# Performance work log

Measured on AMD Instinct MI355X. Metric: run time of the kernel, lower is better.

The kernel has to match this reference:

```python
"""Hybrid decoder trunk: 4 pre-RMSNorm residual layers plus a final RMSNorm.

Even layers (0, 2) run two token mixers as parallel head groups behind ONE
combined input projection and ONE output projection:
  A: causal sliding-window GQA (window 128) with learned per-head sinks.
  B: causal dilated sliding-window attention. Each head uses the LongNet mixture
     (128,1), (512,4), (2048,16). Keys are gathered by stride, and the three
     outputs are merged with weights given by their softmax denominators.
Odd layers (1, 3) run C: multi-head latent attention (DeepSeek-V3 style) with a
low-rank compressed KV and a decoupled rotary key.
Every branch is widened Mamba-style: the input projection also emits a SiLU
gate of the branch width, which multiplies the branch output before the output
projection. A and B get a T5 relative-position bias from one table that is
shared by all layers. C uses its own decoupled RoPE.

Inputs : x (BATCH, SEQ, D_MODEL) float32, positions (BATCH, SEQ) int32, weights.
Output : (BATCH, SEQ, D_MODEL)
"""
import math
import jax, jax.numpy as jnp
from jax import lax
import numpy as np

D_MODEL = 1024
BATCH = 4
SEQ = 4096
DEPTH = 4

HEAD_DIM = 64
BLOCK = 128
A_HEADS = 8
A_KV_HEADS = 2
A_WINDOW = 128
B_HEADS = 8
B_CONFIGS = ((128, 1), (512, 4), (2048, 16))
NUM_BUCKETS = 32
MAX_DISTANCE = 2048
C_HEADS = 16
C_Q_RANK = 256
C_KV_RANK = 128
C_NOPE = 64
C_ROPE = 32
C_V = 64
ROPE_THETA = 10000.0
EPS = 1e-6

A_WIDTH = A_HEADS * HEAD_DIM
A_KV_WIDTH = A_KV_HEADS * HEAD_DIM
B_WIDTH = B_HEADS * HEAD_DIM
AB_WIDTH = A_WIDTH + B_WIDTH
AB_IN = A_WIDTH + 2 * A_KV_WIDTH + 3 * B_WIDTH + AB_WIDTH
C_WIDTH = C_HEADS * C_V
C_IN = C_Q_RANK + C_KV_RANK + C_ROPE + C_WIDTH
N_AB = (DEPTH + 1) // 2
N_C = DEPTH // 2


def rmsnorm(x, w):
    xf = x.astype(jnp.float32)
    y = xf * lax.rsqrt(jnp.mean(xf * xf, axis=-1, keepdims=True) + EPS)
    return (y * w.astype(jnp.float32)).astype(x.dtype)


def t5_bucket(dist):
    """Causal T5 bucket of a non-negative token distance."""
    max_exact = NUM_BUCKETS // 2
    d = jnp.maximum(dist, 1).astype(jnp.float32)
    large = max_exact + (jnp.log(d / max_exact) / math.log(MAX_DISTANCE / max_exact)
                         * (NUM_BUCKETS - max_exact)).astype(jnp.int32)
    large = jnp.minimum(large, NUM_BUCKETS - 1)
    return jnp.where(dist < max_exact, dist, large)


def band_bias(rel_bias_h, dilation, window):
    """Bias (H, Q, 2Q) and in-band mask (Q, 2Q) for a query block vs [prev, cur] key blocks.
    Distances are in strided units. The bias uses the true token distance (x dilation)."""
    i = jnp.arange(BLOCK)[:, None]
    j = jnp.arange(2 * BLOCK)[None, :]
    dist = i + BLOCK - j
    in_band = (dist >= 0) & (dist <= window)
    bucket = t5_bucket(jnp.maximum(dist, 0) * dilation)
    bias = jnp.transpose(rel_bias_h[bucket].astype(jnp.float32), (2, 0, 1))
    return bias, in_band


def banded_attention(q, k, v, bias, in_band, sink=None):
    """Causal sliding-window attention over banded blocks (window <= BLOCK).
    q: (N, L, Hq, dh); k, v: (N, L, Hkv, dh); bias: (Hq, Q, 2Q); sink: (Hq,) or None.
    Returns o (N, L, Hq, dh) and the log of the softmax denominator, lse (N, L, Hq)."""
    n, length, hq, dh = q.shape
    hkv = k.shape[2]
    g = hq // hkv
    nb = -(-length // BLOCK)
    padw = ((0, 0), (0, nb * BLOCK - length), (0, 0), (0, 0))
    qb = jnp.pad(q, padw).reshape(n, nb, BLOCK, hkv, g, dh)
    kb = jnp.pad(k, padw).reshape(n, nb, BLOCK, hkv, dh)
    vb = jnp.pad(v, padw).reshape(n, nb, BLOCK, hkv, dh)

    def with_prev(t):
        prev = jnp.pad(t, ((0, 0), (1, 0), (0, 0), (0, 0), (0, 0)))[:, :-1]
        return jnp.concatenate([prev, t], axis=2)

    kk, vv = with_prev(kb), with_prev(vb)
    s = jnp.einsum('nbqhgd,nbkhd->nbhgqk', qb, kk).astype(jnp.float32) * (dh ** -0.5)
    s = s + bias.reshape(hkv, g, BLOCK, 2 * BLOCK)
    kpos = (jnp.arange(nb)[:, None] - 1) * BLOCK + jnp.arange(2 * BLOCK)[None, :]
    mask = in_band[None] & (kpos >= 0)[:, None, :]
    s = jnp.where(mask[None, :, None, None], s, -jnp.inf)
    m = jnp.max(s, axis=-1, keepdims=True)
    if sink is not None:
        sk = sink.astype(jnp.float32).reshape(1, 1, hkv, g, 1, 1)
        m = jnp.maximum(m, sk)
    p = jnp.exp(s - m)
    denom = jnp.sum(p, axis=-1, keepdims=True)
    if sink is not None:
        denom = denom + jnp.exp(sk - m)
    o = jnp.einsum('nbhgqk,nbkhd->nbqhgd', (p / denom).astype(v.dtype), vv)
    o = o.reshape(n, nb * BLOCK, hq, dh)[:, :length]
    lse = (m + jnp.log(denom))[..., 0]
    lse = jnp.transpose(lse, (0, 1, 4, 2, 3)).reshape(n, nb * BLOCK, hq)[:, :length]
    return o, lse


def to_strided(t, d):
    """(B, S, ...) -> (B*d, ceil(S/d), ...): gather each residue class mod d by stride."""
    b, s = t.shape[:2]
    sp = -(-s // d) * d
    t = jnp.pad(t, ((0, 0), (0, sp - s)) + ((0, 0),) * (t.ndim - 2))
    t = jnp.moveaxis(t.reshape((b, sp // d, d) + t.shape[2:]), 2, 1)
    return t.reshape((b * d, sp // d) + t.shape[3:])


def from_strided(t, b, s, d):
    length = t.shape[1]
    t = jnp.moveaxis(t.reshape((b, d, length) + t.shape[2:]), 1, 2)
    return t.reshape((b, length * d) + t.shape[3:])[:, :s]


def swa_dilated_layer(h, w_in, sinks, w_out, rel_bias):
    """Even layer: A (sliding GQA + sinks) and B (dilated mixture) as parallel head groups."""
    b, s, _ = h.shape
    splits = list(np.cumsum([A_WIDTH, A_KV_WIDTH, A_KV_WIDTH, B_WIDTH, B_WIDTH, B_WIDTH]))
    qa, ka, va, qb, kb, vb, z = jnp.split(h @ w_in, splits, axis=-1)
    qa = qa.reshape(b, s, A_HEADS, HEAD_DIM)
    ka = ka.reshape(b, s, A_KV_HEADS, HEAD_DIM)
    va = va.reshape(b, s, A_KV_HEADS, HEAD_DIM)
    qb, kb, vb = (t.reshape(b, s, B_HEADS, HEAD_DIM) for t in (qb, kb, vb))

    bias_a, band_a = band_bias(rel_bias[:, :A_HEADS], 1, A_WINDOW)
    oa, _ = banded_attention(qa, ka, va, bias_a, band_a, sinks)

    outs, lses = [], []
    for window, dil in B_CONFIGS:
        bias_b, band_b = band_bias(rel_bias[:, A_HEADS:], dil, window // dil)
        o, lse = banded_attention(to_strided(qb, dil), to_strided(kb, dil),
                                  to_strided(vb, dil), bias_b, band_b)
        outs.append(from_strided(o, b, s, dil))
        lses.append(from_strided(lse, b, s, dil))
    wts = jax.nn.softmax(jnp.stack(lses), axis=0)
    ob = jnp.sum(wts[..., None] * jnp.stack(outs).astype(jnp.float32), axis=0).astype(h.dtype)

    o = jnp.concatenate([oa.reshape(b, s, A_WIDTH), ob.reshape(b, s, B_WIDTH)], axis=-1)
    return (o * jax.nn.silu(z)) @ w_out


def rope(t, cos, sin):
    half = t.shape[-1] // 2
    t1, t2 = t[..., :half], t[..., half:]
    return jnp.concatenate([t1 * cos - t2 * sin, t1 * sin + t2 * cos], axis=-1).astype(t.dtype)


def mla_layer(h, positions, w_in, q_norm, w_qb, kv_norm, w_kvb, w_out):
    """Odd layer: multi-head latent attention with a decoupled rotary key, gated."""
    b, s, _ = h.shape
    splits = list(np.cumsum([C_Q_RANK, C_KV_RANK, C_ROPE]))
    c_q, c_kv, k_pe, z = jnp.split(h @ w_in, splits, axis=-1)
    q = (rmsnorm(c_q, q_norm) @ w_qb).reshape(b, s, C_HEADS, C_NOPE + C_ROPE)
    q_nope, q_pe = q[..., :C_NOPE], q[..., C_NOPE:]
    kv = (rmsnorm(c_kv, kv_norm) @ w_kvb).reshape(b, s, C_HEADS, C_NOPE + C_V)
    k_nope, v = kv[..., :C_NOPE], kv[..., C_NOPE:]

    inv_freq = ROPE_THETA ** (-jnp.arange(0, C_ROPE, 2, dtype=jnp.float32) / C_ROPE)
    ang = positions.astype(jnp.float32)[..., None] * inv_freq
    cos, sin = jnp.cos(ang)[:, :, None], jnp.sin(ang)[:, :, None]
    q_pe = rope(q_pe, cos, sin)
    k_pe = rope(k_pe[:, :, None], cos, sin)[:, :, 0]

    scale = (C_NOPE + C_ROPE) ** -0.5
    nb = s // BLOCK
    kpos = jnp.arange(s)

    def to_blocks(t):
        return jnp.moveaxis(t.reshape((b, nb, BLOCK) + t.shape[2:]), 1, 0)

    def attend_block(args):
        qn, qp, blk = args
        sc = (jnp.einsum('bqhd,bkhd->bhqk', qn, k_nope)
              + jnp.einsum('bqhr,bkr->bhqk', qp, k_pe)).astype(jnp.float32) * scale
        qpos = blk * BLOCK + jnp.arange(BLOCK)
        sc = jnp.where(kpos[None, :] <= qpos[:, None], sc, -jnp.inf)
        p = jax.nn.softmax(sc, axis=-1).astype(v.dtype)
        return jnp.einsum('bhqk,bkhd->bqhd', p, v)

    o = lax.map(attend_block, (to_blocks(q_nope), to_blocks(q_pe), jnp.arange(nb)))
    o = jnp.moveaxis(o, 0, 1).reshape(b, s, C_WIDTH)
    return (o * jax.nn.silu(z)) @ w_out


def setup_inputs(seed: int = 0) -> dict:
    key = jax.random.key(seed)
    ks = jax.random.split(key, 16)
    f32 = jnp.float32

    def dense(k, shape):
        return jax.random.normal(k, shape, f32) * shape[-2] ** -0.5

    def gain(k, shape):
        return 1.0 + 0.02 * jax.random.normal(k, shape, f32)

    return {
        "x": jax.random.normal(ks[0], (BATCH, SEQ, D_MODEL), f32),
        "positions": jnp.tile(jnp.arange(SEQ, dtype=jnp.int32)[None, :], (BATCH, 1)),
        "norm_w": gain(ks[1], (DEPTH, D_MODEL)),
        "rel_bias": 0.5 * jax.random.normal(ks[2], (NUM_BUCKETS, A_HEADS + B_HEADS), f32),
        "ab_w_in": dense(ks[3], (N_AB, D_MODEL, AB_IN)),
        "ab_sinks": jax.random.normal(ks[4], (N_AB, A_HEADS), f32),
        "ab_w_out": dense(ks[5], (N_AB, AB_WIDTH, D_MODEL)),
        "c_w_in": dense(ks[6], (N_C, D_MODEL, C_IN)),
        "c_q_norm": gain(ks[7], (N_C, C_Q_RANK)),
        "c_w_qb": dense(ks[8], (N_C, C_Q_RANK, C_HEADS * (C_NOPE + C_ROPE))),
        "c_kv_norm": gain(ks[9], (N_C, C_KV_RANK)),
        "c_w_kvb": dense(ks[10], (N_C, C_KV_RANK, C_HEADS * (C_NOPE + C_V))),
        "c_w_out": dense(ks[11], (N_C, C_WIDTH, D_MODEL)),
        "final_norm": gain(ks[12], (D_MODEL,)),
    }


def reference(x, positions, norm_w, rel_bias, ab_w_in, ab_sinks, ab_w_out,
              c_w_in, c_q_norm, c_w_qb, c_kv_norm, c_w_kvb, c_w_out, final_norm):
    for layer in range(DEPTH):
        h = rmsnorm(x, norm_w[layer])
        i = layer // 2
        if layer % 2 == 0:
            y = swa_dilated_layer(h, ab_w_in[i], ab_sinks[i], ab_w_out[i], rel_bias)
        else:
            y = mla_layer(h, positions, c_w_in[i], c_q_norm[i], c_w_qb[i],
                          c_kv_norm[i], c_w_kvb[i], c_w_out[i])
        x = x + y
    return rmsnorm(x, final_norm)
```

## Files before the change

kernel.hip:

```cpp
#include <hip/hip_runtime.h>
#include <cstdio>
#include <cstdint>

#ifndef FAST_GEMM
#define FAST_GEMM 1
#endif
#ifndef FAST_MLA
#define FAST_MLA 1
#endif
#ifndef MLA_V2
#define MLA_V2 1
#endif
#ifndef FAST_BAND
#define FAST_BAND 1
#endif

#if defined(PROBE_KIND)
#define PROBE_DRY_REPS(K_, CALL) do { if ((K_) == PROBE_KIND) { for (int rep_ = 0; rep_ < PROBE_N; ++rep_) { CALL; __syncthreads(); } } } while (0)
#define PROBE_REPS(K_, COND) (((K_) == PROBE_KIND && (COND)) ? 1 + PROBE_N : 1)
#else
#define PROBE_DRY_REPS(K_, CALL) do { } while (0)
#define PROBE_REPS(K_, COND) 1
#endif

constexpr int NB = 4, S = 4096, T = NB * S, DM = 1024;
constexpr int AB_IN = 3328, QKV_W = 2304;
constexpr int C_IN = 1440, C_INP = 1536;
constexpr float EPS = 1e-6f;
constexpr float LOG2E = 1.4426950408889634f;
constexpr float CQ_AB = 0.125f * LOG2E;
constexpr float CQ_C = 0.10206207261596577f * LOG2E;

constexpr size_t MiB = 1u << 20;
constexpr size_t WS_CTL = 0;
constexpr size_t WS_FCNT = 32768;
constexpr size_t WS_SSQ = 1 * MiB;
constexpr size_t WS_SSQQ = 2 * MiB;
constexpr size_t WS_SSQKV = 2 * MiB + 256 * 1024;
constexpr size_t WS_ROPE = 3 * MiB;
constexpr size_t WS_BT = 5 * MiB;
constexpr size_t WS_W = 6 * MiB;
constexpr size_t W_ABIN = WS_W;
constexpr size_t W_ABOUT = W_ABIN + 2 * (size_t)AB_IN * DM * 2;
constexpr size_t W_CIN = W_ABOUT + 2 * (size_t)DM * DM * 2;
constexpr size_t W_CQB = W_CIN + 2 * (size_t)C_INP * DM * 2;
constexpr size_t W_CKVB = W_CQB + 2 * (size_t)1536 * 256 * 2;
constexpr size_t W_COUT = W_CKVB + 2 * (size_t)2048 * 128 * 2;
constexpr size_t W_END = W_COUT + 2 * (size_t)DM * DM * 2;
static_assert(W_END <= 38 * MiB, "weights");
constexpr size_t WS_XB = 38 * MiB;
constexpr size_t WS_G = 70 * MiB;
constexpr size_t WS_R = 102 * MiB;
constexpr size_t WS_QKV = WS_R;
constexpr size_t WS_OC = WS_R + 72 * MiB;
constexpr size_t WS_LSE = WS_OC + 48 * MiB;
constexpr size_t WS_CQ = WS_R;
constexpr size_t WS_CKV = WS_R + 8 * MiB;
constexpr size_t WS_KPE = WS_R + 12 * MiB;
constexpr size_t WS_Q = WS_R + 13 * MiB;
constexpr size_t WS_K = WS_Q + 48 * MiB;
constexpr size_t WS_V = WS_K + 32 * MiB;
constexpr size_t WS_END = WS_V + 32 * MiB;
static_assert(WS_END <= 256 * MiB, "workspace");

typedef unsigned short bf16_t;
typedef short bf16x8 __attribute__((ext_vector_type(8)));
typedef float f32x4 __attribute__((ext_vector_type(4)));
typedef float f32x2 __attribute__((ext_vector_type(2)));
typedef unsigned u32x4 __attribute__((ext_vector_type(4)));
typedef unsigned u32x2 __attribute__((ext_vector_type(2)));
typedef __bf16 bf16x2_t __attribute__((ext_vector_type(2)));
#define LAS __attribute__((address_space(3)))

__device__ __forceinline__ unsigned pk2(float lo, float hi) { f32x2 v = {lo, hi}; bf16x2_t b = __builtin_convertvector(v, bf16x2_t); return __builtin_bit_cast(unsigned, b); }
__device__ __forceinline__ float bflo(unsigned w) { return __uint_as_float(w << 16); }
__device__ __forceinline__ float bfhi(unsigned w) { return __uint_as_float(w & 0xffff0000u); }
__device__ __forceinline__ float bf2f(bf16_t h) { return __uint_as_float((unsigned)h << 16); }
__device__ __forceinline__ float silu_f(float v) { return v / (1.f + __expf(-v)); }
__device__ __forceinline__ float dot8(bf16x8 a, bf16x8 b, float acc) {
    const u32x4 ua = __builtin_bit_cast(u32x4, a), ub = __builtin_bit_cast(u32x4, b);
#pragma unroll
    for (int i = 0; i < 4; ++i) { acc = fmaf(bflo(ua[i]), bflo(ub[i]), acc); acc = fmaf(bfhi(ua[i]), bfhi(ub[i]), acc); }
    return acc;
}
__device__ __forceinline__ int lane_id() { unsigned z = 0u; asm volatile("" : "+v"(z)); return (int)__builtin_amdgcn_mbcnt_hi(~0u, __builtin_amdgcn_mbcnt_lo(~0u, z)); }
__device__ __forceinline__ float wave_sum(float v) {
#pragma unroll
    for (int o = 1; o < 64; o <<= 1) v += __shfl_xor(v, o);
    return v;
}

constexpr int BM = 256, NXCD = 8, WGM = 8;
struct Unit { int pm, pn; };
struct Gemm { const bf16_t* A; const bf16_t* Bt; int M, N, K, pad; };
struct StaticOrder {
    int nM, nN, nwg, G, c;
    __device__ void init(int M, int N, int G_, int c_) { nM = M / BM; nN = N / BM; nwg = nM * nN; G = G_; c = c_; }
    __device__ bool next(int i, Unit& u) const {
        const long L = (long)i * G + c; if (L >= nwg) return false;
        int wgid = (int)L; { const int q = nwg / NXCD, r = nwg % NXCD, xcd = wgid % NXCD, off = wgid / NXCD; wgid = (xcd < r ? xcd * (q + 1) : r * (q + 1) + (xcd - r) * q) + off; }
        const int nig = WGM * nN, gid = wgid / nig, fm = gid * WGM, gsz = (nM - fm) < WGM ? (nM - fm) : WGM;
        u.pm = fm + ((wgid % nig) % gsz); u.pn = (wgid % nig) / gsz; return true;
    }
    __device__ __forceinline__ void a_ready(const Unit&) const {}
    __device__ __forceinline__ void done(const Unit&) const {}
};

struct ListOrder {
    int first, cnt, nN;
    __device__ bool next(int i, Unit& u) const { if (i >= cnt) return false; const int L = first + i; u.pm = L / nN; u.pn = L - u.pm * nN; return true; }
    __device__ __forceinline__ void a_ready(const Unit&) const {}
    __device__ __forceinline__ void done(const Unit&) const {}
};

__device__ __forceinline__ float rowscale16(const float* ssq, int row) {
    const f32x4* p = (const f32x4*)(ssq + (size_t)row * 16);
    const f32x4 a = p[0], b = p[1], c = p[2], d = p[3];
    const float s = ((a.x + a.y) + (a.z + a.w)) + ((b.x + b.y) + (b.z + b.w)) + ((c.x + c.y) + (c.z + c.w)) + ((d.x + d.y) + (d.z + d.w));
    return rsqrtf(s * (1.f / 1024.f) + EPS);
}
__device__ __forceinline__ float rowscale4(const float* ssq, int row, float inv_n) {
    const f32x4 a = *(const f32x4*)(ssq + (size_t)row * 4);
    return rsqrtf(((a.x + a.y) + (a.z + a.w)) * inv_n + EPS);
}

__device__ __forceinline__ void load_rowscales16(const float* ssq, int row0  , int fq, float mul, float (&rs)[2][4]) {
    f32x4 v[2][4];
#pragma unroll
    for (int ai = 0; ai < 2; ++ai)
#pragma unroll
        for (int m = 0; m < 4; ++m) v[ai][m] = *(const f32x4*)(ssq + (size_t)(row0 + ai * 128 + m * 16) * 16 + 4 * fq);
#pragma unroll
    for (int ai = 0; ai < 2; ++ai)
#pragma unroll
        for (int m = 0; m < 4; ++m) {
            float t = (v[ai][m][0] + v[ai][m][1]) + (v[ai][m][2] + v[ai][m][3]);
            t += __shfl_xor(t, 16); t += __shfl_xor(t, 32);
            rs[ai][m] = rsqrtf(t * (1.f / 1024.f) + EPS) * mul;
        }
}
__device__ __forceinline__ void load_rowscales4(const float* ssq, int row0, float inv_n, float mul, float (&rs)[2][4]) {
    f32x4 v[2][4];
#pragma unroll
    for (int ai = 0; ai < 2; ++ai)
#pragma unroll
        for (int m = 0; m < 4; ++m) v[ai][m] = *(const f32x4*)(ssq + (size_t)(row0 + ai * 128 + m * 16) * 4);
#pragma unroll
    for (int ai = 0; ai < 2; ++ai)
#pragma unroll
        for (int m = 0; m < 4; ++m) rs[ai][m] = rsqrtf(((v[ai][m][0] + v[ai][m][1]) + (v[ai][m][2] + v[ai][m][3])) * inv_n + EPS) * mul;
}

__device__ __forceinline__ void lds_rowscales(const LAS float* rst, int wr, int fr, float mul, float (&rs)[2][4]) {
#pragma unroll
    for (int ai = 0; ai < 2; ++ai)
#pragma unroll
        for (int m = 0; m < 4; ++m) rs[ai][m] = rst[wr * 64 + fr + ai * 128 + m * 16] * mul;
}
struct EpiABin {
    static constexpr bool PERM = true, AFTER_DRAIN = false;
    bf16_t* QKV; bf16_t* G; const float* ssq;
    static constexpr int RS_KIND = 16; __device__ __forceinline__ const float* rs_ptr() const { return ssq; } __device__ __forceinline__ float rs_inv() const { return 1.f / 1024.f; }
    template <bool LRS = false>
    __device__ __forceinline__ void operator()(const f32x4 (&acc)[2][2][4][2], const Unit& u, int wr, int wc, int fr, int fq, const LAS float* rst = nullptr) const {
        const int pn = u.pn;
        const int mode = (pn >= 9) ? 2 : ((pn < 2 || pn == 3 || pn == 4) ? 1 : 0);
        const int row0 = u.pm * BM + wr * 64 + fr;
        float rs[2][4]; if (LRS) lds_rowscales(rst, wr, fr, mode == 1 ? CQ_AB : 1.f, rs); else load_rowscales16(ssq, row0, fq, mode == 1 ? CQ_AB : 1.f, rs);
#pragma unroll
        for (int ai = 0; ai < 2; ++ai)
#pragma unroll
            for (int m = 0; m < 4; ++m) {
                const int row = row0 + ai * 128 + m * 16;
#pragma unroll
                for (int bj = 0; bj < 2; ++bj) {
                    f32x4 v0 = acc[ai][bj][m][0] * rs[ai][m], v1 = acc[ai][bj][m][1] * rs[ai][m];
                    if (mode == 2) {
#pragma unroll
                        for (int e = 0; e < 4; ++e) { v0[e] = silu_f(v0[e]); v1[e] = silu_f(v1[e]); }
                    }
                    const int col = pn * BM + bj * 128 + wc * 32 + 8 * fq;
                    u32x4 w; w.x = pk2(v0[0], v0[1]); w.y = pk2(v0[2], v0[3]); w.z = pk2(v1[0], v1[1]); w.w = pk2(v1[2], v1[3]);
                    if (mode == 2) *(u32x4*)(G + (size_t)row * DM + (col - QKV_W)) = w;
                    else *(u32x4*)(QKV + (size_t)row * QKV_W + col) = w;
                }
            }
    }
};
struct EpiABinHalf {
    static constexpr bool PERM = true, AFTER_DRAIN = false;
    bf16_t* G; const float* ssq; int colofs, pad;
    static constexpr int RS_KIND = 16; __device__ __forceinline__ const float* rs_ptr() const { return ssq; } __device__ __forceinline__ float rs_inv() const { return 1.f / 1024.f; }
    template <bool LRS = false>
    __device__ __forceinline__ void operator()(const f32x4 (&acc)[2][2][4][2], const Unit& u, int wr, int wc, int fr, int fq, const LAS float* rst = nullptr) const {
        const int row0 = u.pm * BM + wr * 64 + fr;
        float rs[2][4]; if (LRS) lds_rowscales(rst, wr, fr, 1.f, rs); else load_rowscales16(ssq, row0, fq, 1.f, rs);
#pragma unroll
        for (int ai = 0; ai < 2; ++ai)
#pragma unroll
            for (int m = 0; m < 4; ++m) {
                const int row = row0 + ai * 128 + m * 16;
                f32x4 v0 = acc[ai][0][m][0] * rs[ai][m], v1 = acc[ai][0][m][1] * rs[ai][m];
#pragma unroll
                for (int e = 0; e < 4; ++e) { v0[e] = silu_f(v0[e]); v1[e] = silu_f(v1[e]); }
                u32x4 w; w.x = pk2(v0[0], v0[1]); w.y = pk2(v0[2], v0[3]); w.z = pk2(v1[0], v1[1]); w.w = pk2(v1[2], v1[3]);
                *(u32x4*)(G + (size_t)row * DM + (12 * BM - QKV_W) + colofs + wc * 32 + 8 * fq) = w;
            }
    }
};
constexpr int XLP = 4096;
typedef float f32x2v __attribute__((ext_vector_type(2)));
__device__ __forceinline__ unsigned pk4_bf8(float a0, float a1, float a2, float a3) {
    int w = __builtin_amdgcn_cvt_pk_bf8_f32(a0, a1, 0, false); w = __builtin_amdgcn_cvt_pk_bf8_f32(a2, a3, w, true); return (unsigned)w;
}
__device__ __forceinline__ void split_hilo(const f32x4& x0, const f32x4& x1, u32x4& hi, u32x2& lo) {
    hi.x = pk2(x0[0], x0[1]); hi.y = pk2(x0[2], x0[3]); hi.z = pk2(x1[0], x1[1]); hi.w = pk2(x1[2], x1[3]);
    lo.x = pk4_bf8(x0[0] - bflo(hi.x), x0[1] - bfhi(hi.x), x0[2] - bflo(hi.y), x0[3] - bfhi(hi.y));
    lo.y = pk4_bf8(x1[0] - bflo(hi.z), x1[1] - bfhi(hi.z), x1[2] - bflo(hi.w), x1[3] - bfhi(hi.w));
}
__device__ __forceinline__ void join_hilo(const u32x4& hi, const u32x2& lo, f32x4& x0, f32x4& x1) {
    const f32x2v a = __builtin_amdgcn_cvt_pk_f32_bf8((int)lo.x, false), b = __builtin_amdgcn_cvt_pk_f32_bf8((int)lo.x, true);
    const f32x2v c = __builtin_amdgcn_cvt_pk_f32_bf8((int)lo.y, false), d = __builtin_amdgcn_cvt_pk_f32_bf8((int)lo.y, true);
    x0[0] = bflo(hi.x) + a.x; x0[1] = bfhi(hi.x) + a.y; x0[2] = bflo(hi.y) + b.x; x0[3] = bfhi(hi.y) + b.y;
    x1[0] = bflo(hi.z) + c.x; x1[1] = bfhi(hi.z) + c.y; x1[2] = bflo(hi.w) + d.x; x1[3] = bfhi(hi.w) + d.y;
}
struct EpiOut {
    static constexpr bool PERM = true, AFTER_DRAIN = false;
    bf16_t* XB; unsigned char* XL; float* ssq;
    static constexpr int RS_KIND = 0; __device__ __forceinline__ const float* rs_ptr() const { return nullptr; } __device__ __forceinline__ float rs_inv() const { return 0.f; }
    template <bool LRS = false>
    __device__ __forceinline__ void operator()(const f32x4 (&acc)[2][2][4][2], const Unit& u, int wr, int wc, int fr, int fq, const LAS float* rst = nullptr) const {
        const int row0 = u.pm * BM + wr * 64 + fr, col0 = u.pn * BM + wc * 32 + 8 * fq;
#pragma unroll
        for (int ai = 0; ai < 2; ++ai) {
            u32x4 bh[4][2]; u32x2 bl[4][2];
#pragma unroll
            for (int m = 0; m < 4; ++m)
#pragma unroll
                for (int bj = 0; bj < 2; ++bj) {
                    const size_t r = (size_t)(row0 + ai * 128 + m * 16);
                    bh[m][bj] = *(const u32x4*)(XB + r * DM + col0 + bj * 128); bl[m][bj] = *(const u32x2*)(XL + r * XLP + col0 + bj * 128);
                }
            asm volatile("" ::: "memory");
#pragma unroll
            for (int m = 0; m < 4; ++m) {
                const size_t r = (size_t)(row0 + ai * 128 + m * 16);
                float ss = 0.f;
#pragma unroll
                for (int bj = 0; bj < 2; ++bj) {
                    f32x4 x0, x1; join_hilo(bh[m][bj], bl[m][bj], x0, x1);
                    x0 += acc[ai][bj][m][0]; x1 += acc[ai][bj][m][1];
                    u32x4 hi; u32x2 lo; split_hilo(x0, x1, hi, lo);
                    *(u32x4*)(XB + r * DM + col0 + bj * 128) = hi; *(u32x2*)(XL + r * XLP + col0 + bj * 128) = lo;
                    ss += ((x0[0] * x0[0] + x0[1] * x0[1]) + (x0[2] * x0[2] + x0[3] * x0[3])) + ((x1[0] * x1[0] + x1[1] * x1[1]) + (x1[2] * x1[2] + x1[3] * x1[3]));
                }
                ss += __shfl_xor(ss, 16); ss += __shfl_xor(ss, 32);
                if (fq == 0) ssq[r * 16 + u.pn * 4 + wc] = ss;
            }
            asm volatile("" ::: "memory");
        }
    }
};
struct EpiOutFin {
    static constexpr bool PERM = true, AFTER_DRAIN = true;
    const bf16_t* XB; const unsigned char* XL; float* out; float* ssq; unsigned* cnt; const float* fw;
    static constexpr int RS_KIND = 0; __device__ __forceinline__ const float* rs_ptr() const { return nullptr; } __device__ __forceinline__ float rs_inv() const { return 0.f; }
    __device__ __forceinline__ void fused(f32x4 (&acc)[2][2][4][2], const Unit& u, int wr, int wc, int fr, int fq, LAS unsigned char* lds, int wid, int lane) const {
        const int row0 = u.pm * BM + wr * 64 + fr, col0 = u.pn * BM + wc * 32 + 8 * fq;
#pragma unroll
        for (int ai = 0; ai < 2; ++ai) {
            u32x4 bh[4][2]; u32x2 bl[4][2];
#pragma unroll
            for (int m = 0; m < 4; ++m)
#pragma unroll
                for (int bj = 0; bj < 2; ++bj) {
                    const size_t r = (size_t)(row0 + ai * 128 + m * 16);
                    bh[m][bj] = *(const u32x4*)(XB + r * DM + col0 + bj * 128); bl[m][bj] = *(const u32x2*)(XL + r * XLP + col0 + bj * 128);
                }
            asm volatile("" ::: "memory");
#pragma unroll
            for (int m = 0; m < 4; ++m) {
                float ss = 0.f;
#pragma unroll
                for (int bj = 0; bj < 2; ++bj) {
                    f32x4 x0, x1; join_hilo(bh[m][bj], bl[m][bj], x0, x1);
                    x0 += acc[ai][bj][m][0]; x1 += acc[ai][bj][m][1];
                    acc[ai][bj][m][0] = x0; acc[ai][bj][m][1] = x1;
                    ss += ((x0[0] * x0[0] + x0[1] * x0[1]) + (x0[2] * x0[2] + x0[3] * x0[3])) + ((x1[0] * x1[0] + x1[1] * x1[1]) + (x1[2] * x1[2] + x1[3] * x1[3]));
                }
                ss += __shfl_xor(ss, 16); ss += __shfl_xor(ss, 32);
                if (fq == 0) __hip_atomic_store(ssq + (size_t)(row0 + ai * 128 + m * 16) * 16 + u.pn * 4 + wc, ss, __ATOMIC_RELAXED, __HIP_MEMORY_SCOPE_AGENT);
            }
            asm volatile("" ::: "memory");
        }
        f32x4 wv[2][2];
#pragma unroll
        for (int bj = 0; bj < 2; ++bj)
#pragma unroll
            for (int n = 0; n < 2; ++n) wv[bj][n] = *(const f32x4*)(fw + col0 + bj * 128 + n * 4);
        asm volatile("s_waitcnt vmcnt(0)" ::: "memory");
        __builtin_amdgcn_s_barrier(); asm volatile("" ::: "memory");
        if (wid == 0) {
            if (lane == 0) {
                __hip_atomic_fetch_add(cnt + 64 * u.pm, 1u, __ATOMIC_RELAXED, __HIP_MEMORY_SCOPE_AGENT);
                unsigned sp = 0;
                while (__hip_atomic_load(cnt + 64 * u.pm, __ATOMIC_RELAXED, __HIP_MEMORY_SCOPE_AGENT) < 4u) { __builtin_amdgcn_s_sleep(2); if (++sp > (1u << 22)) break; }
                __builtin_amdgcn_fence(__ATOMIC_ACQUIRE, "agent");
            }
        }
        asm volatile("s_waitcnt vmcnt(0) lgkmcnt(0)" ::: "memory");
        __builtin_amdgcn_s_barrier(); asm volatile("" ::: "memory");
        f32x4 pv[2][4];
#pragma unroll
        for (int ai = 0; ai < 2; ++ai)
#pragma unroll
            for (int m = 0; m < 4; ++m) {
                const float* sp_ = ssq + (size_t)(row0 + ai * 128 + m * 16) * 16 + 4 * fq;
#pragma unroll
                for (int e = 0; e < 4; ++e) pv[ai][m][e] = __hip_atomic_load(sp_ + e, __ATOMIC_RELAXED, __HIP_MEMORY_SCOPE_AGENT);
            }
#pragma unroll
        for (int ai = 0; ai < 2; ++ai)
#pragma unroll
            for (int m = 0; m < 4; ++m) {
                float t = (pv[ai][m][0] + pv[ai][m][1]) + (pv[ai][m][2] + pv[ai][m][3]);
                t += __shfl_xor(t, 16); t += __shfl_xor(t, 32);
                const float rs = rsqrtf(t * (1.f / 1024.f) + EPS);
#pragma unroll
                for (int bj = 0; bj < 2; ++bj)
#pragma unroll
                    for (int n = 0; n < 2; ++n)
                        *(f32x4*)(out + (size_t)(row0 + ai * 128 + m * 16) * DM + col0 + bj * 128 + n * 4) = acc[ai][bj][m][n] * rs * wv[bj][n];
            }
    }
};
struct EpiCin {
    static constexpr bool PERM = false, AFTER_DRAIN = false;
    bf16_t* CQ; bf16_t* CKV; bf16_t* KPE; bf16_t* G; const float* ssq; float* ssqq; float* ssqkv; const float* rope; int pn_off, pad;
    static constexpr int RS_KIND = 16; __device__ __forceinline__ const float* rs_ptr() const { return ssq; } __device__ __forceinline__ float rs_inv() const { return 1.f / 1024.f; }
    template <bool LRS = false>
    __device__ __forceinline__ void operator()(const f32x4 (&acc)[2][2][4][2], const Unit& u, int wr, int wc, int fr, int fq, const LAS float* rst = nullptr) const {
        const int pn = u.pn + pn_off;
        const int row0 = u.pm * BM + wr * 64 + fr;
        float rs[2][4]; if (LRS) lds_rowscales(rst, wr, fr, 1.f, rs); else load_rowscales16(ssq, row0, fq, 1.f, rs);
        if (pn == 0) {
#pragma unroll
            for (int ai = 0; ai < 2; ++ai)
#pragma unroll
                for (int m = 0; m < 4; ++m) {
                    const int row = row0 + ai * 128 + m * 16;
                    float ss = 0.f;
#pragma unroll
                    for (int bj = 0; bj < 2; ++bj)
#pragma unroll
                        for (int n = 0; n < 2; ++n) {
                            const f32x4 v = acc[ai][bj][m][n] * rs[ai][m];
                            u32x2 w; w.x = pk2(v[0], v[1]); w.y = pk2(v[2], v[3]);
                            *(u32x2*)(CQ + (size_t)row * 256 + bj * 128 + wc * 32 + n * 16 + 4 * fq) = w;
                            ss += (v[0] * v[0] + v[1] * v[1]) + (v[2] * v[2] + v[3] * v[3]);
                        }
                    ss += __shfl_xor(ss, 16); ss += __shfl_xor(ss, 32);
                    if (fq == 0) ssqq[(size_t)row * 4 + wc] = ss;
                }
        } else if (pn == 1) {
#pragma unroll
            for (int ai = 0; ai < 2; ++ai) {
                f32x4 cs[4], sn[4];
                if (wc == 0) {
#pragma unroll
                    for (int m = 0; m < 4; ++m) { const float* rp = rope + (size_t)(row0 + ai * 128 + m * 16) * 32 + 4 * fq; cs[m] = *(const f32x4*)rp; sn[m] = *(const f32x4*)(rp + 16); }
                }
                asm volatile("" ::: "memory");
#pragma unroll
                for (int m = 0; m < 4; ++m) {
                    const int row = row0 + ai * 128 + m * 16;
                    float ss = 0.f;
#pragma unroll
                    for (int n = 0; n < 2; ++n) {
                        const f32x4 v = acc[ai][0][m][n] * rs[ai][m];
                        u32x2 w; w.x = pk2(v[0], v[1]); w.y = pk2(v[2], v[3]);
                        *(u32x2*)(CKV + (size_t)row * 128 + wc * 32 + n * 16 + 4 * fq) = w;
                        ss += (v[0] * v[0] + v[1] * v[1]) + (v[2] * v[2] + v[3] * v[3]);
                    }
                    ss += __shfl_xor(ss, 16); ss += __shfl_xor(ss, 32);
                    if (fq == 0) ssqkv[(size_t)row * 4 + wc] = ss;
                    if (wc == 0) {
                        const f32x4 t1 = acc[ai][1][m][0] * rs[ai][m], t2 = acc[ai][1][m][1] * rs[ai][m];
                        const f32x4 o1 = t1 * cs[m] - t2 * sn[m], o2 = t1 * sn[m] + t2 * cs[m];
                        u32x2 w1, w2; w1.x = pk2(o1[0], o1[1]); w1.y = pk2(o1[2], o1[3]); w2.x = pk2(o2[0], o2[1]); w2.y = pk2(o2[2], o2[3]);
                        *(u32x2*)(KPE + (size_t)row * 32 + 4 * fq) = w1;
                        *(u32x2*)(KPE + (size_t)row * 32 + 16 + 4 * fq) = w2;
                    }
                }
                asm volatile("" ::: "memory");
            }
        } else {
#pragma unroll
            for (int ai = 0; ai < 2; ++ai)
#pragma unroll
                for (int m = 0; m < 4; ++m) {
                    const int row = row0 + ai * 128 + m * 16;
#pragma unroll
                    for (int bj = 0; bj < 2; ++bj)
#pragma unroll
                        for (int n = 0; n < 2; ++n) {
                            const f32x4 v = acc[ai][bj][m][n] * rs[ai][m];
                            u32x2 w; w.x = pk2(silu_f(v[0]), silu_f(v[1])); w.y = pk2(silu_f(v[2]), silu_f(v[3]));
                            *(u32x2*)(G + (size_t)row * DM + (pn - 2) * BM + bj * 128 + wc * 32 + n * 16 + 4 * fq) = w;
                        }
                }
        }
    }
};
struct EpiQ {
    static constexpr bool PERM = false, AFTER_DRAIN = false;
    bf16_t* Q; const float* ssqq; const float* rope;
    static constexpr int RS_KIND = 4; __device__ __forceinline__ const float* rs_ptr() const { return ssqq; } __device__ __forceinline__ float rs_inv() const { return 1.f / 256.f; }
    template <bool LRS = false>
    __device__ __forceinline__ void operator()(const f32x4 (&acc)[2][2][4][2], const Unit& u, int wr, int wc, int fr, int fq, const LAS float* rst = nullptr) const {
        const int pn = u.pn;
        const int row0 = u.pm * BM + wr * 64 + fr;
        float rq[2][4]; if (LRS) lds_rowscales(rst, wr, fr, CQ_C, rq); else load_rowscales4(ssqq, row0, 1.f / 256.f, CQ_C, rq);
        if (pn < 4) {
#pragma unroll
            for (int ai = 0; ai < 2; ++ai)
#pragma unroll
                for (int m = 0; m < 4; ++m) {
                    const int row = row0 + ai * 128 + m * 16;
#pragma unroll
                    for (int bj = 0; bj < 2; ++bj)
#pragma unroll
                        for (int n = 0; n < 2; ++n) {
                            const f32x4 v = acc[ai][bj][m][n] * rq[ai][m];
                            const int col = pn * BM + bj * 128 + wc * 32 + n * 16 + 4 * fq, h = col >> 6, d = col & 63;
                            u32x2 w; w.x = pk2(v[0], v[1]); w.y = pk2(v[2], v[3]);
                            *(u32x2*)(Q + (size_t)row * 1536 + h * 96 + d) = w;
                        }
                }
        } else {
#pragma unroll
            for (int ai = 0; ai < 2; ++ai) {
                f32x4 cs[4], sn[4];
#pragma unroll
                for (int m = 0; m < 4; ++m) { const float* rp = rope + (size_t)(row0 + ai * 128 + m * 16) * 32 + 4 * fq; cs[m] = *(const f32x4*)rp; sn[m] = *(const f32x4*)(rp + 16); }
                asm volatile("" ::: "memory");
#pragma unroll
                for (int m = 0; m < 4; ++m) {
                    const int row = row0 + ai * 128 + m * 16;
#pragma unroll
                    for (int bj = 0; bj < 2; ++bj) {
                        const int h = 8 * (pn - 4) + 4 * bj + wc;
                        const f32x4 t1 = acc[ai][bj][m][0] * rq[ai][m], t2 = acc[ai][bj][m][1] * rq[ai][m];
                        const f32x4 o1 = t1 * cs[m] - t2 * sn[m], o2 = t1 * sn[m] + t2 * cs[m];
                        u32x2 w1, w2; w1.x = pk2(o1[0], o1[1]); w1.y = pk2(o1[2], o1[3]); w2.x = pk2(o2[0], o2[1]); w2.y = pk2(o2[2], o2[3]);
                        *(u32x2*)(Q + (size_t)row * 1536 + h * 96 + 64 + 4 * fq) = w1;
                        *(u32x2*)(Q + (size_t)row * 1536 + h * 96 + 80 + 4 * fq) = w2;
                    }
                }
                asm volatile("" ::: "memory");
            }
        }
    }
};
struct EpiKV {
    static constexpr bool PERM = true, AFTER_DRAIN = false;
    bf16_t* K; bf16_t* V; const float* ssqkv;
    static constexpr int RS_KIND = 4; __device__ __forceinline__ const float* rs_ptr() const { return ssqkv; } __device__ __forceinline__ float rs_inv() const { return 1.f / 128.f; }
    template <bool LRS = false>
    __device__ __forceinline__ void operator()(const f32x4 (&acc)[2][2][4][2], const Unit& u, int wr, int wc, int fr, int fq, const LAS float* rst = nullptr) const {
        const int row0 = u.pm * BM + wr * 64 + fr;
        float rk[2][4]; if (LRS) lds_rowscales(rst, wr, fr, 1.f, rk); else load_rowscales4(ssqkv, row0, 1.f / 128.f, 1.f, rk);
#pragma unroll
        for (int ai = 0; ai < 2; ++ai)
#pragma unroll
            for (int m = 0; m < 4; ++m) {
                const int row = row0 + ai * 128 + m * 16;
#pragma unroll
                for (int bj = 0; bj < 2; ++bj) {
                    const int h = 2 * u.pn + bj, cc = wc * 32 + 8 * fq;
                    const f32x4 v0 = acc[ai][bj][m][0] * rk[ai][m], v1 = acc[ai][bj][m][1] * rk[ai][m];
                    u32x4 w; w.x = pk2(v0[0], v0[1]); w.y = pk2(v0[2], v0[3]); w.z = pk2(v1[0], v1[1]); w.w = pk2(v1[2], v1[3]);
                    if (wc < 2) *(u32x4*)(K + (size_t)row * 1024 + h * 64 + cc) = w;
                    else *(u32x4*)(V + (size_t)row * 1024 + h * 64 + (cc - 64)) = w;
                }
            }
    }
};

template <class Epi>
__global__ __launch_bounds__(256) void naive_gemm_k(Gemm g, Epi E) {
    const int tid = threadIdx.x, wc = tid >> 6, lane = tid & 63, fr = lane & 15, fq = lane >> 4;
    const int K = g.K, nN = g.N / BM, nhu = 2 * (g.M / BM) * nN;
    for (int hu = blockIdx.x; hu < nhu; hu += gridDim.x) {
        const int wr = hu & 1; Unit u; u.pm = (hu >> 1) / nN; u.pn = (hu >> 1) % nN;
        f32x4 acc[2][2][4][2];
#pragma unroll
        for (int a = 0; a < 2; ++a)
#pragma unroll
            for (int b = 0; b < 2; ++b)
#pragma unroll
                for (int m = 0; m < 4; ++m)
#pragma unroll
                    for (int n = 0; n < 2; ++n) acc[a][b][m][n] = (f32x4){0.f, 0.f, 0.f, 0.f};
        const bf16_t* Ab = g.A + (size_t)(u.pm * BM + wr * 64 + fr) * K;
        const bf16_t* Bb = g.Bt + (size_t)(u.pn * BM + wc * 32) * K;
#pragma unroll 1
        for (int k0 = 0; k0 < K; k0 += 8) {
#pragma unroll
            for (int ai = 0; ai < 2; ++ai) {
                bf16x8 a[4];
#pragma unroll
                for (int m = 0; m < 4; ++m) a[m] = *(const bf16x8*)(Ab + (size_t)(ai * 128 + m * 16) * K + k0);
#pragma unroll
                for (int bj = 0; bj < 2; ++bj)
#pragma unroll
                    for (int n = 0; n < 2; ++n)
#pragma unroll
                        for (int e = 0; e < 4; ++e) {
                            const int cw = Epi::PERM ? (8 * fq + 4 * n + e) : (16 * n + 4 * fq + e);
                            const bf16x8 b = *(const bf16x8*)(Bb + (size_t)(bj * 128 + cw) * K + k0);
#pragma unroll
                            for (int m = 0; m < 4; ++m) acc[ai][bj][m][n][e] = dot8(a[m], b, acc[ai][bj][m][n][e]);
                        }
            }
        }
        E(acc, u, wr, wc, fr, fq);
    }
}

#define PG8_LAS __attribute__((address_space(3)))
constexpr int BK = 64, HALF = 128, HTB = HALF * BK * 2, STAGE_BYTES = 8 * HTB;
__host__ __device__ __forceinline__ int lds_byte(int r, int c) { const int st = (r >> 4) * 2 + (c >> 5), rr = r & 15, cc = c & 31, ob = rr * 64 + cc * 2; return st * 1024 + (ob ^ (((ob >> 9) & 1) << 5)); }
__host__ __device__ __forceinline__ void stage_rc(int b, int& R, int& C) { const int st = b / 1024, sb = b % 1024, swz = sb ^ (((sb >> 9) & 1) << 5); R = (st >> 1) * 16 + swz / 64; C = (st & 1) * 32 + (swz % 64) / 2; }
__host__ __device__ __forceinline__ int perm32(int rho) { const int n = rho >> 4, i = rho & 15; return 8 * (i >> 2) + 4 * n + (i & 3); }
template <class Epi, class Sched, bool ALIGN_EPI = false, bool SP2 = false, bool HALFN = false>
__device__ __forceinline__ void gemm_phase(PG8_LAS unsigned char* lds, const Gemm g, const Sched& S, const Epi& E, int wave_s) {
    int tid_ = wave_s * 64 + lane_id(); asm volatile("" : "+v"(tid_));
    const int tid = tid_, wid = __builtin_amdgcn_readfirstlane(tid >> 6), lane = tid & 63, wr = wid >> 2, wc = wid & 3, fr = lane & 15, fq = lane >> 4;
    const int K = g.K, nt = K / BK;
    unsigned voffA[2], voffB[2];
#pragma unroll
    for (int i = 0; i < 2; ++i) { int R, C; stage_rc(tid * 16 + i * 8192, R, C); const int Rb = Epi::PERM ? ((R & ~31) + perm32(R & 31)) : R;
        voffA[i] = (unsigned)(R * K + C) * 2u; voffB[i] = (unsigned)(Rb * K + C) * 2u; }
    const size_t kstep = (size_t)(BK * 2);
    const size_t hstep = (size_t)HALF * K * 2;
    const size_t tstep = 2 * hstep;
    const unsigned ldsw = (unsigned)wid * 1024u;
    const int aoff = lds_byte(wr * 64 + fr, fq * 8), boff = lds_byte(wc * 32 + fr, fq * 8);
#define PG8_SA(b, h) (((b) * 2 + (h)) * HTB)
#define PG8_SB(b, h) ((4 + (b) * 2 + (h)) * HTB)
#define PG8_STAGE(bufoff, gbase, voff) do { _Pragma("unroll") for (int _i = 0; _i < 2; ++_i) \
        __builtin_amdgcn_global_load_lds((const unsigned*)((const char*)(gbase) + (voff)[_i]), (PG8_LAS unsigned*)(lds + (bufoff) + ldsw + _i * 8192), 16, 0, 0); } while (0)
#define PG8_LDA(dst, b, h) do { _Pragma("unroll") for (int m = 0; m < 4; ++m) _Pragma("unroll") for (int k = 0; k < 2; ++k) dst[m][k] = *(const PG8_LAS bf16x8*)(lds + PG8_SA(b, h) + aoff + m * 2048 + k * 1024); } while (0)
#define PG8_LDB(dst, b, h) do { _Pragma("unroll") for (int n = 0; n < 2; ++n) _Pragma("unroll") for (int k = 0; k < 2; ++k) dst[n][k] = *(const PG8_LAS bf16x8*)(lds + PG8_SB(b, h) + boff + n * 2048 + k * 1024); } while (0)
#define PG8_MMA(ai, bj, At, Bt) do { __builtin_amdgcn_s_setprio(1); _Pragma("unroll") for (int m = 0; m < 4; ++m) _Pragma("unroll") for (int n = 0; n < 2; ++n) _Pragma("unroll") for (int k = 0; k < 2; ++k) \
        acc[ai][bj][m][n] = __builtin_amdgcn_mfma_f32_16x16x32_bf16(Bt[n][k], At[m][k], acc[ai][bj][m][n], 0, 0, 0); __builtin_amdgcn_s_setprio(0); } while (0)
#define PG8_WAIT_V(n) asm volatile("s_waitcnt vmcnt(" #n ")" ::: "memory")
#define PG8_WAIT_L(n) asm volatile("s_waitcnt lgkmcnt(" #n ")" ::: "memory")
#define PG8_BAR __builtin_amdgcn_s_barrier()
#define PG8_SCHED __builtin_amdgcn_sched_barrier(0)
    Unit cur, nxt; int ui = 0;
    if (!S.next(0, cur)) return;
    f32x4 acc[2][2][4][2];
#pragma unroll
    for (int a = 0; a < 2; ++a)
#pragma unroll
        for (int b = 0; b < 2; ++b)
#pragma unroll
            for (int m = 0; m < 4; ++m)
#pragma unroll
                for (int n = 0; n < 2; ++n) acc[a][b][m][n] = (f32x4){0.f, 0.f, 0.f, 0.f};
    bf16x8 At[4][2], B0[2][2], B1[2][2];
    const char* cA = (const char*)g.A + (size_t)cur.pm * tstep; const char* cB = (const char*)g.Bt + (size_t)cur.pn * tstep;
    S.a_ready(cur);
    constexpr int RS_MAXU = 8, RS_Q = (Epi::RS_KIND == 16) ? 4 : 1;
    unsigned rs_off_ = 8 * HTB; asm volatile("" : "+s"(rs_off_));
    PG8_LAS float* rst = (PG8_LAS float*)(lds + rs_off_);
    f32x4 rsv[RS_MAXU / 2][RS_Q]; bool rsok[RS_MAXU / 2];
    if constexpr (Epi::RS_KIND != 0) {
        const float* rsrc = E.rs_ptr(); const int r_ = tid & 255, jp_ = tid >> 8;
#pragma unroll
        for (int jj = 0; jj < RS_MAXU / 2; ++jj) { Unit uu; rsok[jj] = S.next(jp_ + 2 * jj, uu);
            if (rsok[jj]) { const float* pr = rsrc + (size_t)(uu.pm * BM + r_) * Epi::RS_KIND;
#pragma unroll
                for (int q = 0; q < RS_Q; ++q) rsv[jj][q] = *(const f32x4*)(pr + 4 * q); } }
        asm volatile("" ::: "memory");
    }
#define RS_COMBINE() do { if constexpr (Epi::RS_KIND != 0) { PG8_WAIT_V(8); const float inv_ = E.rs_inv(); const int r_ = tid & 255, jp_ = tid >> 8; \
        _Pragma("unroll") for (int jj = 0; jj < RS_MAXU / 2; ++jj) if (rsok[jj]) { f32x4 t_ = rsv[jj][0]; _Pragma("unroll") for (int q = 1; q < RS_Q; ++q) t_ += rsv[jj][q]; \
            rst[(jp_ + 2 * jj) * 256 + r_] = rsqrtf(((t_[0] + t_[1]) + (t_[2] + t_[3])) * inv_ + EPS); } } } while (0)
    if constexpr (SP2) {
        PG8_STAGE(PG8_SB(0, 0), cB, voffB); PG8_STAGE(PG8_SB(0, 1), cB + hstep, voffB); PG8_STAGE(PG8_SA(0, 0), cA, voffA); PG8_STAGE(PG8_SA(0, 1), cA + hstep, voffA);
        RS_COMBINE();
        if (wr == 1) PG8_BAR;
        PG8_WAIT_V(2); PG8_BAR;
        PG8_STAGE(PG8_SB(1, 0), cB + kstep, voffB); PG8_STAGE(PG8_SA(1, 0), cA + kstep, voffA); PG8_STAGE(PG8_SB(1, 1), cB + hstep + kstep, voffB);
        PG8_WAIT_V(6); PG8_BAR;
    } else {
        PG8_STAGE(PG8_SB(0, 0), cB, voffB); PG8_STAGE(PG8_SA(0, 0), cA, voffA); PG8_STAGE(PG8_SB(0, 1), cB + hstep, voffB); PG8_STAGE(PG8_SA(0, 1), cA + hstep, voffA);
        RS_COMBINE();
        if (wr == 1) PG8_BAR;
        PG8_WAIT_V(4); PG8_BAR;
        PG8_STAGE(PG8_SB(1, 0), cB + kstep, voffB); PG8_STAGE(PG8_SA(1, 0), cA + kstep, voffA); PG8_STAGE(PG8_SB(1, 1), cB + hstep + kstep, voffB);
        PG8_WAIT_V(6); PG8_BAR;
    }
    for (;;) {
        const bool has_next = S.next(ui + 1, nxt);
        const char* nA = has_next ? (const char*)g.A + (size_t)nxt.pm * tstep : cA; const char* nB = has_next ? (const char*)g.Bt + (size_t)nxt.pn * tstep : cB;
        for (int t = 0; t < nt; t += 2) {
            const bool last = (t == nt - 2);
            const char* a1 = cA + (size_t)(t + 1) * kstep;
            const char* a2 = last ? nA : cA + (size_t)(t + 2) * kstep; const char* b2 = last ? nB : cB + (size_t)(t + 2) * kstep;
            const char* a3 = a2 + kstep; const char* b3 = b2 + kstep;
            if (last && has_next) S.a_ready(nxt);
            if constexpr (SP2) {
            PG8_LDB(B0, 0, 0); if constexpr (!HALFN) PG8_LDB(B1, 0, 1); PG8_SCHED; PG8_LDA(At, 0, 0); PG8_STAGE(PG8_SA(1, 1), a1 + hstep, voffA);
            PG8_WAIT_V(8); PG8_WAIT_L(0); PG8_BAR; PG8_MMA(0, 0, At, B0); if constexpr (!HALFN) PG8_MMA(0, 1, At, B1); PG8_BAR; PG8_SCHED;
            PG8_LDA(At, 0, 1); PG8_STAGE(PG8_SB(0, 0), b2, voffB); PG8_STAGE(PG8_SB(0, 1), b2 + hstep, voffB); PG8_STAGE(PG8_SA(0, 0), a2, voffA);
            PG8_WAIT_V(8); PG8_WAIT_L(0); PG8_BAR; PG8_MMA(1, 0, At, B0); if constexpr (!HALFN) PG8_MMA(1, 1, At, B1); PG8_BAR; PG8_SCHED;
            PG8_LDB(B0, 1, 0); if constexpr (!HALFN) PG8_LDB(B1, 1, 1); PG8_SCHED; PG8_LDA(At, 1, 0); PG8_STAGE(PG8_SA(0, 1), a2 + hstep, voffA);
            PG8_WAIT_V(8); PG8_WAIT_L(0); PG8_BAR; PG8_MMA(0, 0, At, B0); if constexpr (!HALFN) PG8_MMA(0, 1, At, B1); PG8_BAR; PG8_SCHED;
            PG8_LDA(At, 1, 1); PG8_STAGE(PG8_SB(1, 0), b3, voffB); PG8_STAGE(PG8_SB(1, 1), b3 + hstep, voffB); PG8_STAGE(PG8_SA(1, 0), a3, voffA);
            PG8_WAIT_V(8); PG8_WAIT_L(0); PG8_BAR; PG8_MMA(1, 0, At, B0); if constexpr (!HALFN) PG8_MMA(1, 1, At, B1); PG8_BAR; PG8_SCHED;
            } else {
            PG8_LDB(B0, 0, 0); PG8_SCHED; PG8_LDA(At, 0, 0); PG8_STAGE(PG8_SA(1, 1), a1 + hstep, voffA);
            PG8_WAIT_L(8); PG8_BAR; PG8_WAIT_L(0); PG8_MMA(0, 0, At, B0); PG8_BAR; PG8_SCHED;
            PG8_LDB(B1, 0, 1); PG8_STAGE(PG8_SB(0, 0), b2, voffB);
            PG8_BAR; PG8_WAIT_L(0); PG8_MMA(0, 1, At, B1); PG8_BAR;
            PG8_LDA(At, 0, 1); PG8_STAGE(PG8_SA(0, 0), a2, voffA);
            PG8_BAR; PG8_WAIT_L(0); PG8_MMA(1, 0, At, B0); PG8_BAR; PG8_SCHED;
            PG8_STAGE(PG8_SB(0, 1), b2 + hstep, voffB);
            PG8_WAIT_V(6); PG8_BAR; PG8_MMA(1, 1, At, B1); PG8_BAR;
            PG8_LDB(B0, 1, 0); PG8_SCHED; PG8_LDA(At, 1, 0); PG8_STAGE(PG8_SA(0, 1), a2 + hstep, voffA);
            PG8_WAIT_L(8); PG8_BAR; PG8_WAIT_L(0); PG8_MMA(0, 0, At, B0); PG8_BAR; PG8_SCHED;
            PG8_LDB(B1, 1, 1); PG8_STAGE(PG8_SB(1, 0), b3, voffB);
            PG8_BAR; PG8_WAIT_L(0); PG8_MMA(0, 1, At, B1); PG8_BAR;
            PG8_LDA(At, 1, 1); PG8_STAGE(PG8_SA(1, 0), a3, voffA);
            PG8_BAR; PG8_WAIT_L(0); PG8_MMA(1, 0, At, B0); PG8_BAR; PG8_SCHED;
            PG8_STAGE(PG8_SB(1, 1), b3 + hstep, voffB);
            PG8_WAIT_V(6); PG8_BAR; PG8_MMA(1, 1, At, B1); PG8_BAR;
            }
        }
        if constexpr (ALIGN_EPI) { if (wr == 0) PG8_BAR; }
        if constexpr (!Epi::AFTER_DRAIN) { const int le_ = lane_id(); E.template operator()<true>(acc, cur, wr, wc, le_ & 15, le_ >> 4, rst + ui * 256); S.done(cur); }
        if (!has_next) break;
#pragma unroll
        for (int a = 0; a < 2; ++a)
#pragma unroll
            for (int b = 0; b < 2; ++b)
#pragma unroll
                for (int m = 0; m < 4; ++m)
#pragma unroll
                    for (int n = 0; n < 2; ++n) acc[a][b][m][n] = (f32x4){0.f, 0.f, 0.f, 0.f};
        cur = nxt; cA = nA; cB = nB; ++ui;
        if constexpr (ALIGN_EPI) { if (wr == 1) PG8_BAR; }
    }
    PG8_WAIT_V(0);
    if constexpr (!ALIGN_EPI) { if (wr == 0) PG8_BAR; }
    PG8_BAR;
    if constexpr (Epi::AFTER_DRAIN) { E.fused(acc, cur, wr, wc, fr, fq, lds, wid, lane); S.done(cur); }
#undef RS_COMBINE
#undef PG8_SA
#undef PG8_SB
#undef PG8_STAGE
#undef PG8_LDA
#undef PG8_LDB
#undef PG8_MMA
#undef PG8_WAIT_V
#undef PG8_WAIT_L
#undef PG8_BAR
#undef PG8_SCHED
}


struct ConvItem { const float* W; const float* kscale; bf16_t* WT; int K, N, srcn0, dstn0, k0; };
__device__ __forceinline__ void conv_load(const ConvItem& c, f32x4 (&v)[8], f32x4& ks0, f32x4& ks1, int lane) {
    const int c8 = lane & 7, r8 = lane >> 3;
    if (c.srcn0 >= 0) {
        const float* p = c.W + (size_t)(c.k0 + r8) * c.N + c.srcn0 + 4 * c8;
#pragma unroll
        for (int r = 0; r < 8; ++r) v[r] = *(const f32x4*)(p + (size_t)(8 * r) * c.N);
    } else {
#pragma unroll
        for (int r = 0; r < 8; ++r) v[r] = (f32x4){0.f, 0.f, 0.f, 0.f};
    }
    ks0 = (f32x4){1.f, 1.f, 1.f, 1.f}; ks1 = ks0;
    if (c.kscale) { ks0 = *(const f32x4*)(c.kscale + c.k0 + 8 * c8); ks1 = *(const f32x4*)(c.kscale + c.k0 + 8 * c8 + 4); }
}
struct ConvOut { bf16_t* p; int K; };
__device__ __forceinline__ void conv_finish(const ConvOut& c, const f32x4 (&v)[8], const f32x4& ks0, const f32x4& ks1, LAS float* scr, int lane) {
    const int c8 = lane & 7, r8 = lane >> 3;
#pragma unroll
    for (int r = 0; r < 8; ++r) {
        LAS float* d = scr + (8 * r + r8) * 33 + 4 * c8;
        d[0] = v[r][0]; d[1] = v[r][1]; d[2] = v[r][2]; d[3] = v[r][3];
    }
    asm volatile("s_waitcnt lgkmcnt(0)" ::: "memory");
#pragma unroll
    for (int j = 0; j < 4; ++j) {
        const int n = r8 + 8 * j; const LAS float* s = scr + (8 * c8) * 33 + n;
        u32x4 o; o.x = pk2(s[0 * 33] * ks0[0], s[1 * 33] * ks0[1]); o.y = pk2(s[2 * 33] * ks0[2], s[3 * 33] * ks0[3]); o.z = pk2(s[4 * 33] * ks1[0], s[5 * 33] * ks1[1]); o.w = pk2(s[6 * 33] * ks1[2], s[7 * 33] * ks1[3]);
        *(u32x4*)(c.p + (size_t)n * c.K + 8 * c8) = o;
    }
    asm volatile("s_waitcnt lgkmcnt(0)" ::: "memory");
}

struct Args {
    const float* x; const int* pos; const float* norm_w; const float* rel_bias; const float* ab_w_in; const float* ab_sinks; const float* ab_w_out;
    const float* c_w_in; const float* c_q_norm; const float* c_w_qb; const float* c_kv_norm; const float* c_w_kvb; const float* c_w_out; const float* final_norm;
    float* out; unsigned char* ws; int ph_lo, ph_hi;
};

__device__ __forceinline__ int t5_bucket(int dist) {
    if (dist < 16) return dist;
    int large = 16 + (int)(logf((float)dist / 16.f) / logf(128.f) * 16.f);
    return large < 31 ? large : 31;
}

template <int PART>
__device__ __forceinline__ void prologue(const Args& a, LAS unsigned char* lds, int gw, int NGW, int lane, int wave) {
    unsigned char* ws = a.ws;
    LAS float* scr = (LAS float*)(lds + wave * 16384);
    constexpr int I_ABIN = 16 * (AB_IN / 32), I_SQ = 16 * 32, I_CIN = 16 * (C_INP / 32), I_CQB = 4 * 48, I_CKVB = 2 * 64;
    constexpr int PER = I_ABIN + I_SQ + I_CIN + I_CQB + I_CKVB + I_SQ;
    constexpr int IT_LO = (PART == 0) ? 0 : (PART == 2) ? PER + I_ABIN : I_ABIN, IT_HI = (PART == 0) ? I_ABIN : (PART == 1) ? PER + I_ABIN : 2 * PER;
    auto item_of = [&](int it) -> ConvItem {
        const int li = it / PER; int r = it % PER;
        if (r < I_ABIN) { const int nb = AB_IN / 32, kb = r / nb, n0 = (r % nb) * 32;
            return ConvItem{a.ab_w_in + (size_t)li * DM * AB_IN, a.norm_w + (2 * li) * DM, (bf16_t*)(ws + W_ABIN) + (size_t)li * AB_IN * DM, DM, AB_IN, n0, n0, kb * 64}; }
        r -= I_ABIN;
        if (r < I_SQ) { const int kb = r / 32, n0 = (r % 32) * 32;
            return ConvItem{a.ab_w_out + (size_t)li * DM * DM, nullptr, (bf16_t*)(ws + W_ABOUT) + (size_t)li * DM * DM, DM, DM, n0, n0, kb * 64}; }
        r -= I_SQ;
        if (r < I_CIN) { const int nb = C_INP / 32, kb = r / nb, n0 = (r % nb) * 32;
            const int src = (n0 < 416) ? n0 : ((n0 < 512) ? -1 : n0 - 96);
            return ConvItem{a.c_w_in + (size_t)li * DM * C_IN, a.norm_w + (2 * li + 1) * DM, (bf16_t*)(ws + W_CIN) + (size_t)li * C_INP * DM, DM, C_IN, src, n0, kb * 64}; }
        r -= I_CIN;
        if (r < I_CQB) { const int kb = r / 48, n0 = (r % 48) * 32;
            const int src = (n0 < 1024) ? ((n0 >> 6) * 96 + (n0 & 63)) : (((n0 - 1024) >> 5) * 96 + 64);
            return ConvItem{a.c_w_qb + (size_t)li * 256 * 1536, a.c_q_norm + li * 256, (bf16_t*)(ws + W_CQB) + (size_t)li * 1536 * 256, 256, 1536, src, n0, kb * 64}; }
        r -= I_CQB;
        if (r < I_CKVB) { const int kb = r / 64, n0 = (r % 64) * 32;
            return ConvItem{a.c_w_kvb + (size_t)li * 128 * 2048, a.c_kv_norm + li * 128, (bf16_t*)(ws + W_CKVB) + (size_t)li * 2048 * 128, 128, 2048, n0, n0, kb * 64}; }
        r -= I_CKVB;
        { const int kb = r / 32, n0 = (r % 32) * 32;
            return ConvItem{a.c_w_out + (size_t)li * DM * DM, nullptr, (bf16_t*)(ws + W_COUT) + (size_t)li * DM * DM, DM, DM, n0, n0, kb * 64}; }
    };
    f32x4 nx[4]; int npos = 0;
    if (PART == 0) { if (gw < T) {
#pragma unroll
        for (int j = 0; j < 4; ++j) nx[j] = ((const f32x4*)(a.x + (size_t)gw * DM) + lane)[64 * j];
        npos = a.pos[gw];
    } }
    {
        ConvOut oa{nullptr, 0}; f32x4 va[8], ka0, ka1; bool have = false;
#pragma unroll 1
        for (int it = IT_LO + gw;; it += NGW) {
            const bool hn = it < IT_HI;
            ConvOut ob{nullptr, 0}; f32x4 vb[8], kb0, kb1;
            if (hn) { const ConvItem c = item_of(it); conv_load(c, vb, kb0, kb1, lane); ob = ConvOut{c.WT + (size_t)c.dstn0 * c.K + c.k0, c.K}; }
            if (have) conv_finish(oa, va, ka0, ka1, scr, lane);
            if (!hn) break;
#pragma unroll
            for (int r = 0; r < 8; ++r) va[r] = vb[r];
            ka0 = kb0; ka1 = kb1; oa = ob; have = true;
        }
    }
    if (PART != 0) return;
    bf16_t* XB = (bf16_t*)(ws + WS_XB); float* ssq = (float*)(ws + WS_SSQ); float* rope = (float*)(ws + WS_ROPE);
    auto do_row = [&](int row, const f32x4 (&v4)[4], int pos) {
        float s = 0.f;
#pragma unroll
        for (int j = 0; j < 4; ++j) {
            const f32x4 v = v4[j];
            s += (v[0] * v[0] + v[1] * v[1]) + (v[2] * v[2] + v[3] * v[3]);
            u32x2 w; w.x = pk2(v[0], v[1]); w.y = pk2(v[2], v[3]);
            const unsigned wl = pk4_bf8(v[0] - bflo(w.x), v[1] - bfhi(w.x), v[2] - bflo(w.y), v[3] - bfhi(w.y));
            *((u32x2*)(XB + (size_t)row * DM) + lane + 64 * j) = w;
            *((unsigned*)((unsigned char*)a.out + (size_t)row * XLP) + lane + 64 * j) = wl;
        }
        s = wave_sum(s);
        if (lane < 16) ssq[(size_t)row * 16 + lane] = (lane == 0) ? s : 0.f;
        if (lane < 32) {
            const int i = lane & 15;
            const float inv_freq = exp2f(-(float)(2 * i) / 32.f * 13.287712379549449f);
            const float ang = (float)pos * inv_freq;
            rope[(size_t)row * 32 + lane] = (lane < 16) ? cosf(ang) : sinf(ang);
        }
    };
    f32x4 nb[4]; int nposb = 0;
    if (gw + NGW < T) {
#pragma unroll
        for (int j = 0; j < 4; ++j) nb[j] = ((const f32x4*)(a.x + (size_t)(gw + NGW) * DM) + lane)[64 * j];
        nposb = a.pos[gw + NGW];
    }
    for (int row = gw; row < T; row += 2 * NGW) {
        f32x4 v4[4]; int pos = npos;
#pragma unroll
        for (int j = 0; j < 4; ++j) v4[j] = nx[j];
        if (row + 2 * NGW < T) {
#pragma unroll
            for (int j = 0; j < 4; ++j) nx[j] = ((const f32x4*)(a.x + (size_t)(row + 2 * NGW) * DM) + lane)[64 * j];
            npos = a.pos[row + 2 * NGW];
        }
        asm volatile("" ::: "memory");
        do_row(row, v4, pos);
        if (row + NGW < T) {
            pos = nposb;
#pragma unroll
            for (int j = 0; j < 4; ++j) v4[j] = nb[j];
            if (row + 3 * NGW < T) {
#pragma unroll
                for (int j = 0; j < 4; ++j) nb[j] = ((const f32x4*)(a.x + (size_t)(row + 3 * NGW) * DM) + lane)[64 * j];
                nposb = a.pos[row + 3 * NGW];
            }
            asm volatile("" ::: "memory");
            do_row(row + NGW, v4, pos);
        }
    }
    float* bt = (float*)(ws + WS_BT);
    for (int i = gw * 64 + lane; i < 4 * 8 * 192; i += NGW * 64) {
        const int cfg = i / (8 * 192), h = (i / 192) % 8, delta = i % 192 - 31;
        const int dil = (cfg <= 1) ? 1 : ((cfg == 2) ? 4 : 16);
        float v = -INFINITY;
        if (delta >= 0 && delta <= 128) v = a.rel_bias[t5_bucket(delta * dil) * 16 + (cfg == 0 ? h : 8 + h)] * LOG2E;
        bt[i] = v;
    }
}

__device__ __forceinline__ void final_norm_phase(const Args& a, int gw, int NGW, int lane) {
    const float* ssq = (const float*)(a.ws + WS_SSQ); const bf16_t* XB = (const bf16_t*)(a.ws + WS_XB); const unsigned char* XL = (const unsigned char*)a.out;
    for (int row = gw; row < T; row += NGW) {
        const float rs = rowscale16(ssq, row);
        u32x2 h[4]; unsigned l[4];
#pragma unroll
        for (int j = 0; j < 4; ++j) { h[j] = *((const u32x2*)(XB + (size_t)row * DM) + lane + 64 * j); l[j] = *((const unsigned*)(XL + (size_t)row * XLP) + lane + 64 * j); }
        asm volatile("" ::: "memory");
        f32x4* xr = (f32x4*)(a.out + (size_t)row * DM) + lane;
        const f32x4* wv = (const f32x4*)a.final_norm + lane;
#pragma unroll
        for (int j = 0; j < 4; ++j) { const f32x2v la = __builtin_amdgcn_cvt_pk_f32_bf8((int)l[j], false), lb = __builtin_amdgcn_cvt_pk_f32_bf8((int)l[j], true);
            f32x4 v; v[0] = bflo(h[j].x) + la.x; v[1] = bfhi(h[j].x) + la.y; v[2] = bflo(h[j].y) + lb.x; v[3] = bfhi(h[j].y) + lb.y;
            xr[64 * j] = v * rs * wv[64 * j]; }
    }
}

typedef float f32x16 __attribute__((ext_vector_type(16)));
typedef short s16x4 __attribute__((ext_vector_type(4)));

namespace mla2 {
constexpr int KSLOT = 12288, VSLOT = 8192;
constexpr int L_K = 0, L_V = 3 * KSLOT, L_WS = L_V + 3 * VSLOT, L_OST = L_WS + 8 * 256, L_QS = L_OST + 8 * 4096, L_END = L_QS + 8 * 6144;
constexpr int THRL = 8;
typedef __attribute__((address_space(3))) const char* lds_cptr;
typedef short v4i16_t __attribute__((ext_vector_type(4)));
#define SBAR() __builtin_amdgcn_sched_barrier(0)
#define WAIT_BAR(N) asm volatile("s_waitcnt vmcnt(" #N ") lgkmcnt(0)\n\ts_barrier" ::: "memory")
__device__ __forceinline__ int crow(int r, int hi) { return (r & 3) + 8 * (r >> 2) + 4 * hi; }
__device__ __forceinline__ void glds16(const void* sbase, unsigned voff, unsigned lds_dst) { unsigned keep;
    asm volatile("s_mov_b32 %0, m0\n\ts_mov_b32 m0, %2\n\ts_nop 0\n\tglobal_load_lds_dwordx4 %1, %3\n\ts_mov_b32 m0, %0" : "=&s"(keep) : "v"(voff), "s"(lds_dst), "s"(sbase) : "memory"); }
__device__ __forceinline__ s16x4 vtr(lds_cptr p) { return __builtin_bit_cast(s16x4, __builtin_amdgcn_ds_read_tr16_b64_v4i16((__attribute__((address_space(3))) v4i16_t*)p)); }
__device__ __forceinline__ void cmask(f32x16& p0, f32x16& p1, int jb, int qrel, int hi) {
    const int kb = 64 * jb + 4 * hi;
#pragma unroll
    for (int r = 0; r < 16; ++r) { const int kv = kb + (r & 3) + 8 * (r >> 2); if (kv > qrel) p0[r] = -INFINITY; if (kv + 32 > qrel) p1[r] = -INFINITY; }
}
#define MX3(a, b, c) __builtin_fmaxf(__builtin_fmaxf((a), (b)), (c))
__device__ __forceinline__ float rowmax(const f32x16& p0, const f32x16& p1) {
    float a = MX3(p0[0], p0[1], p1[0]), b = MX3(p0[2], p0[3], p1[1]); a = MX3(a, p1[2], p1[3]);
#pragma unroll
    for (int r = 4; r < 16; r += 4) { a = MX3(a, p0[r], p0[r + 1]); b = MX3(b, p0[r + 2], p0[r + 3]); a = MX3(a, p1[r], p1[r + 1]); b = MX3(b, p1[r + 2], p1[r + 3]); }
    float m = __builtin_fmaxf(a, b);
    auto rr = __builtin_amdgcn_permlane32_swap(__float_as_uint(m), __float_as_uint(m), false, false);
    return __builtin_fmaxf(__uint_as_float(rr[0]), __uint_as_float(rr[1]));
}

template <bool DRY>
__device__ __forceinline__ void unit(int b, int h, int qb, const bf16_t* __restrict__ Q, const bf16_t* __restrict__ K, const bf16_t* __restrict__ KPE, const bf16_t* __restrict__ V, bf16_t* G, char* shm, int wid, int& s0, bool pre, bool has_next, int nqb) {
    const int lane = lane_id(), r32 = lane & 31, hi = lane >> 5;
    const long rowbase = (long)b * S; const int q0 = qb * 256;
    const bf16_t* Qw = Q + (rowbase + q0 + wid * 32) * 1536 + h * 96;
    const bf16_t* Kh = K + rowbase * 1024 + h * 64; const bf16_t* Ph = KPE + rowbase * 32; const bf16_t* Vh = V + rowbase * 1024 + h * 64;
    const unsigned lds0 = (unsigned)(uintptr_t)shm;
    float* wsf = (float*)(shm + L_WS) + wid * 64;
    const unsigned koffA = (unsigned)((lane * 1024 + wid * 8) * 2), koffB = (unsigned)((lane * 32 + (wid & 3) * 8) * 2);
    const unsigned voffv = (unsigned)(((16 * (wid & 3) + (lane >> 2)) * 1024 + (wid >> 2) * 32 + (lane & 3) * 8) * 2);
    const unsigned kdstA = lds0 + L_K + wid * 1024, kdstB = lds0 + L_K + (8 + (wid & 3)) * 1024, vdst = lds0 + L_V + wid * 1024;
#define DMA_K(t, sl) do { glds16(Kh + (long)(t) * 64 * 1024, koffA, (unsigned)__builtin_amdgcn_readfirstlane(kdstA + (sl) * KSLOT)); \
                          glds16(Ph + (long)(t) * 64 * 32, koffB, (unsigned)__builtin_amdgcn_readfirstlane(kdstB + (sl) * KSLOT)); } while (0)
#define DMA_V(t, sl) glds16(Vh + (long)(t) * 64 * 1024, voffv, (unsigned)__builtin_amdgcn_readfirstlane(vdst + (sl) * VSLOT))
    const lds_cptr shm3 = (lds_cptr)shm;
    const lds_cptr kp0 = shm3 + L_K + hi * 1024 + r32 * 16;
    const lds_cptr vp0 = shm3 + L_V + ((lane >> 4) & 1) * 32 + (lane & 3) * 8 + (4 * hi + ((lane & 15) >> 2)) * 64;
    const int NT = 4 * (qb + 1);
    const int s1 = (s0 == 2) ? 0 : s0 + 1, s2 = (s1 == 2) ? 0 : s1 + 1;
    if (!pre) { DMA_K(0, s0); DMA_V(0, s0); DMA_K(1, s1); DMA_K(2, s2); }
    const lds_cptr qsp = shm3 + L_QS + wid * 6144 + lane * 16;
    if (!pre) {
        bf16x8 qg[6];
#pragma unroll
        for (int s = 0; s < 6; ++s) qg[s] = *(const bf16x8*)(Qw + (long)r32 * 1536 + s * 16 + hi * 8);
#pragma unroll
        for (int s = 0; s < 6; ++s) *(__attribute__((address_space(3))) bf16x8*)(qsp + s * 1024) = qg[s];
    }
    bf16x8 qr[6];
#pragma unroll
    for (int s = 0; s < 6; ++s) qr[s] = *(const __attribute__((address_space(3))) bf16x8*)(qsp + s * 1024);
    float mhat = 0.f, l_reg = 0.f; f32x16 o[2]; o[0] = f32x16{}; o[1] = f32x16{}; const f32x16 zero16 = f32x16{};
    f32x16 negm = f32x16{};
    const int qrel = wid * 32 + r32;
    bool resc = false;
    bf16x8 kf[12];
#define KLOAD2(sl, j) do { kf[2 * (j)] = *(const __attribute__((address_space(3))) bf16x8*)(kp0 + (sl) * KSLOT + (j) * 2048); \
                           kf[2 * (j) + 1] = *(const __attribute__((address_space(3))) bf16x8*)(kp0 + (sl) * KSLOT + (j) * 2048 + 512); } while (0)
#define RESC() do { if (resc) { asm volatile("s_waitcnt lgkmcnt(0)" ::: "memory"); \
        _Pragma("unroll") for (int d_ = 0; d_ < 2; ++d_) _Pragma("unroll") for (int r = 0; r < 16; ++r) o[d_][r] *= wsf[crow(r, hi)]; } } while (0)
    f32x16 pA0, pA1, pB0, pB1;
    int sl_prev = s0, sl_cur = s0, sl_next = s1;
#define ROT() do { sl_prev = sl_cur; sl_cur = sl_next; sl_next = (sl_next == 2) ? 0 : sl_next + 1; } while (0)
    WAIT_BAR(5);
    { KLOAD2(s0, 0); KLOAD2(s0, 1); KLOAD2(s0, 2); KLOAD2(s0, 3); KLOAD2(s0, 4); KLOAD2(s0, 5);
      pA0 = __builtin_amdgcn_mfma_f32_32x32x16_bf16(kf[0], qr[0], zero16, 0, 0, 0); pA1 = __builtin_amdgcn_mfma_f32_32x32x16_bf16(kf[1], qr[0], zero16, 0, 0, 0);
#pragma unroll
      for (int s = 1; s < 6; ++s) { pA0 = __builtin_amdgcn_mfma_f32_32x32x16_bf16(kf[2 * s], qr[s], pA0, 0, 0, 0); pA1 = __builtin_amdgcn_mfma_f32_32x32x16_bf16(kf[2 * s + 1], qr[s], pA1, 0, 0, 0); }
      if (NT == 4) cmask(pA0, pA1, 0, qrel, hi);
      const float rm = rowmax(pA0, pA1); mhat = rm;
#pragma unroll
      for (int r = 0; r < 16; ++r) { pA0[r] -= rm; pA1[r] -= rm; negm[r] = -rm; }
      asm volatile("" : "+v"(negm));
#pragma unroll
      for (int r = 0; r < 16; ++r) { pA0[r] = __builtin_amdgcn_exp2f(pA0[r]); pA1[r] = __builtin_amdgcn_exp2f(pA1[r]); } }
    WAIT_BAR(0);
    DMA_K(3, s0); DMA_V(1, s1);
    ROT();
    KLOAD2(sl_cur, 0); KLOAD2(sl_cur, 1); KLOAD2(sl_cur, 2); KLOAD2(sl_cur, 3); KLOAD2(sl_cur, 4); KLOAD2(sl_cur, 5);
    WAIT_BAR(3);
    bf16x8 qfa = *(const __attribute__((address_space(3))) bf16x8*)(qsp), qfb;
    s16x4 vlo[8], vhi[8]; u32x4 pw0, pw1, pw2, pw3;
#define PKW(P, B) pk2(P[B], P[(B) + 1])
#define PAF(k) __builtin_bit_cast(bf16x8, pw##k)
#define VFR(i) (bf16x8){vlo[i][0], vlo[i][1], vlo[i][2], vlo[i][3], vhi[i][0], vhi[i][1], vhi[i][2], vhi[i][3]}
#define PIN(x) asm volatile("" : "+v"(x))
#define EX(v) __builtin_amdgcn_exp2f(v)
#define VRD(i) do { vlo[i] = vtr(vp_ + (((i) >> 2) * 4096 + ((i) & 3) * 1024)); vhi[i] = vtr(vp_ + (((i) >> 2) * 4096 + ((i) & 3) * 1024 + 512)); } while (0)
#define QK(Cx, kk, qv, first) Cx = __builtin_amdgcn_mfma_f32_32x32x16_bf16(kf[kk], qv, (first) ? negm : Cx, 0, 0, 0)
#define QLD(dst, s) dst = *(const __attribute__((address_space(3))) bf16x8*)(qsp + (s) * 1024)
#define GAPA3(RD, MF, A0, A1, A2, PK_STMT) do { RD; SBAR(); MF; sacc += A0; sacc += A1; sacc += A2; PIN(sacc); PK_STMT; SBAR(); } while (0)
#define GAPB(KR, MF, X, B) do { KR; MF; X[B] = EX(X[B]); X[(B) + 1] = EX(X[(B) + 1]); X[(B) + 2] = EX(X[(B) + 2]); X[(B) + 3] = EX(X[(B) + 3]); PIN(X); SBAR(); } while (0)
#define STEP(C0, C1, P0, P1, t, GK, GV, GL, BAND) do { SBAR(); \
    const lds_cptr vp_ = vp0 + sl_prev * VSLOT; \
    float sacc = (P0[0] + P0[1]); \
    GAPA3(QLD(qfb, 1), QK(C0, 0, qfa, true),   P0[2],  P0[3],  P0[4],  pw0[0] = PKW(P0, 0); pw0[1] = PKW(P0, 2); PIN(pw0)); \
    GAPA3((void)0, QK(C1, 1, qfa, true),   P0[5],  P0[6],  P0[7],  pw0[2] = PKW(P0, 4); pw0[3] = PKW(P0, 6); PIN(pw0)); \
    GAPA3(QLD(qfa, 2), QK(C0, 2, qfb, false),  P0[8],  P0[9],  P0[10], pw1[0] = PKW(P0, 8); pw1[1] = PKW(P0, 10); PIN(pw1)); \
    GAPA3((void)0, QK(C1, 3, qfb, false),  P0[11], P0[12], P0[13], pw1[2] = PKW(P0, 12); pw1[3] = PKW(P0, 14); PIN(pw1)); \
    GAPA3(QLD(qfb, 3), QK(C0, 4, qfa, false),  P0[14], P0[15], P1[0],  pw2[0] = PKW(P1, 0); PIN(pw2)); \
    GAPA3((void)0, QK(C1, 5, qfa, false),  P1[1],  P1[2],  P1[3],  pw2[1] = PKW(P1, 2); PIN(pw2)); \
    GAPA3(QLD(qfa, 4), QK(C0, 6, qfb, false),  P1[4],  P1[5],  P1[6],  pw2[2] = PKW(P1, 4); PIN(pw2)); \
    GAPA3((void)0, QK(C1, 7, qfb, false),  P1[7],  P1[8],  P1[9],  pw2[3] = PKW(P1, 6); PIN(pw2)); \
    GAPA3({ QLD(qfb, 5); VRD(0); }, QK(C0, 8, qfa, false), P1[10], P1[11], P1[12], pw3[0] = PKW(P1, 8); PIN(pw3)); \
    GAPA3(VRD(1), QK(C1, 9, qfa, false), P1[13], P1[14], P1[15], pw3[1] = PKW(P1, 10); PIN(pw3)); \
    GAPA3(VRD(2), QK(C0, 10, qfb, false), 0.f, 0.f, 0.f,         pw3[2] = PKW(P1, 12); PIN(pw3)); \
    GAPA3(VRD(3), QK(C1, 11, qfb, false), 0.f, 0.f, 0.f,         pw3[3] = PKW(P1, 14); PIN(pw3)); \
    l_reg += sacc; \
    if (GK) { DMA_K((t) + 3, sl_cur); } if (GV) { DMA_V((t) + 1, sl_next); } \
    if (BAND) { const int jb_ = (t) - (NT - 4); if (jb_ >= 0) cmask(C0, C1, jb_, qrel, hi); } \
    { const float rm = rowmax(C0, C1); \
      resc = false; \
      if (__builtin_expect(__any(rm > (float)THRL), 0)) { const float dl = __builtin_fmaxf(rm, 0.f); mhat += dl; \
        _Pragma("unroll") for (int r = 0; r < 16; ++r) { C0[r] -= dl; C1[r] -= dl; } \
        _Pragma("unroll") for (int r = 0; r < 16; ++r) negm[r] = -mhat; asm volatile("" : "+v"(negm)); \
        const float f = __builtin_amdgcn_exp2f(-dl); l_reg *= f; if (hi == 0) wsf[r32] = f; resc = true; } } \
    SBAR(); \
    GAPB({ VRD(4); SBAR(); },                                    o[0] = __builtin_amdgcn_mfma_f32_32x32x16_bf16(PAF(0), VFR(0), o[0], 0, 0, 0), C0, 0); \
    GAPB({ if (GL) { KLOAD2(sl_next, 0); } VRD(5); SBAR(); },     o[0] = __builtin_amdgcn_mfma_f32_32x32x16_bf16(PAF(1), VFR(1), o[0], 0, 0, 0), C0, 4); \
    GAPB({ if (GL) { KLOAD2(sl_next, 1); } VRD(6); SBAR(); },     o[0] = __builtin_amdgcn_mfma_f32_32x32x16_bf16(PAF(2), VFR(2), o[0], 0, 0, 0), C0, 8); \
    GAPB({ if (GL) { KLOAD2(sl_next, 2); } VRD(7); SBAR(); },     o[0] = __builtin_amdgcn_mfma_f32_32x32x16_bf16(PAF(3), VFR(3), o[0], 0, 0, 0), C0, 12); \
    GAPB({ if (GL) { KLOAD2(sl_next, 3); SBAR(); } },             o[1] = __builtin_amdgcn_mfma_f32_32x32x16_bf16(PAF(0), VFR(4), o[1], 0, 0, 0), C1, 0); \
    GAPB({ if (GL) { KLOAD2(sl_next, 4); SBAR(); } },             o[1] = __builtin_amdgcn_mfma_f32_32x32x16_bf16(PAF(1), VFR(5), o[1], 0, 0, 0), C1, 4); \
    GAPB({ if (GL) { KLOAD2(sl_next, 5); SBAR(); } },             o[1] = __builtin_amdgcn_mfma_f32_32x32x16_bf16(PAF(2), VFR(6), o[1], 0, 0, 0), C1, 8); \
    GAPB({ QLD(qfa, 0); SBAR(); },                                 o[1] = __builtin_amdgcn_mfma_f32_32x32x16_bf16(PAF(3), VFR(7), o[1], 0, 0, 0), C1, 12); \
    } while (0)
    int t = 1;
    for (; t + 5 < NT; t += 2) {
        STEP(pB0, pB1, pA0, pA1, t, true, true, true, false);       WAIT_BAR(3); RESC(); ROT();
        STEP(pA0, pA1, pB0, pB1, t + 1, true, true, true, false);   WAIT_BAR(3); RESC(); ROT();
    }
#define ENDW(tt) do { if ((tt) + 3 < NT) { WAIT_BAR(3); } else if ((tt) + 2 < NT) { WAIT_BAR(1); } else { WAIT_BAR(0); } } while (0)
    for (; t + 1 < NT; t += 2) {
        STEP(pB0, pB1, pA0, pA1, t, (t + 3 < NT), (t + 1 < NT), (t + 1 < NT), true);           ENDW(t);     RESC(); ROT();
        STEP(pA0, pA1, pB0, pB1, t + 1, (t + 4 < NT), (t + 2 < NT), (t + 2 < NT), true);       ENDW(t + 1); RESC(); ROT();
    }
    if (has_next) { const int n0 = sl_next, n1 = (n0 == 2) ? 0 : n0 + 1, n2 = (n1 == 2) ? 0 : n1 + 1; DMA_K(0, n0); DMA_V(0, n0); DMA_K(1, n1); DMA_K(2, n2); }
    s0 = sl_next;
    STEP(pB0, pB1, pA0, pA1, NT - 1, false, false, false, true); RESC();
    bf16x8 qn[6];
    if (has_next) { const bf16_t* Qn = Q + (rowbase + nqb * 256 + wid * 32 + r32) * 1536 + h * 96 + hi * 8;
#pragma unroll
        for (int s = 0; s < 6; ++s) qn[s] = *(const bf16x8*)(Qn + s * 16); }
    { float sacc = pB0[0] + pB0[1];
#pragma unroll
      for (int r = 2; r < 16; ++r) sacc += pB0[r];
#pragma unroll
      for (int r = 0; r < 16; ++r) sacc += pB1[r];
      l_reg += sacc;
      pw0 = (u32x4){PKW(pB0, 0), PKW(pB0, 2), PKW(pB0, 4), PKW(pB0, 6)}; pw1 = (u32x4){PKW(pB0, 8), PKW(pB0, 10), PKW(pB0, 12), PKW(pB0, 14)};
      pw2 = (u32x4){PKW(pB1, 0), PKW(pB1, 2), PKW(pB1, 4), PKW(pB1, 6)}; pw3 = (u32x4){PKW(pB1, 8), PKW(pB1, 10), PKW(pB1, 12), PKW(pB1, 14)};
      SBAR();
      const lds_cptr vp_ = vp0 + sl_cur * VSLOT;
#pragma unroll
      for (int d0 = 0; d0 < 2; ++d0) {
#pragma unroll
          for (int i = 0; i < 4; ++i) VRD(4 * d0 + i);
      }
      o[0] = __builtin_amdgcn_mfma_f32_32x32x16_bf16(PAF(0), VFR(0), o[0], 0, 0, 0); o[0] = __builtin_amdgcn_mfma_f32_32x32x16_bf16(PAF(1), VFR(1), o[0], 0, 0, 0);
      o[0] = __builtin_amdgcn_mfma_f32_32x32x16_bf16(PAF(2), VFR(2), o[0], 0, 0, 0); o[0] = __builtin_amdgcn_mfma_f32_32x32x16_bf16(PAF(3), VFR(3), o[0], 0, 0, 0);
      o[1] = __builtin_amdgcn_mfma_f32_32x32x16_bf16(PAF(0), VFR(4), o[1], 0, 0, 0); o[1] = __builtin_amdgcn_mfma_f32_32x32x16_bf16(PAF(1), VFR(5), o[1], 0, 0, 0);
      o[1] = __builtin_amdgcn_mfma_f32_32x32x16_bf16(PAF(2), VFR(6), o[1], 0, 0, 0); o[1] = __builtin_amdgcn_mfma_f32_32x32x16_bf16(PAF(3), VFR(7), o[1], 0, 0, 0); }
    bf16_t* Gw = G + (rowbase + q0 + wid * 32) * 1024 + h * 64;
    u32x4 gvv[4];
#pragma unroll
    for (int i = 0; i < 4; ++i) gvv[i] = *(const u32x4*)(Gw + (long)(i * 8 + (lane >> 3)) * 1024 + (lane & 7) * 8);
    { auto rr = __builtin_amdgcn_permlane32_swap(__float_as_uint(l_reg), __float_as_uint(l_reg), false, false); l_reg = __uint_as_float(rr[0]) + __uint_as_float(rr[1]); }
    if (hi == 0) wsf[32 + r32] = l_reg;
    asm volatile("s_waitcnt lgkmcnt(0)" ::: "memory");
    { bf16_t* stg = (bf16_t*)(shm + L_OST) + wid * 2048;
#pragma unroll
      for (int r = 0; r < 16; ++r) { const int orow = crow(r, hi); const float rl = __builtin_amdgcn_rcpf(wsf[32 + orow]);
          stg[orow * 64 + r32] = (bf16_t)(pk2(o[0][r] * rl, 0.f) & 0xffffu); stg[orow * 64 + 32 + r32] = (bf16_t)(pk2(o[1][r] * rl, 0.f) & 0xffffu); }
      asm volatile("s_waitcnt lgkmcnt(0)" ::: "memory");
#pragma unroll
      for (int i = 0; i < 4; ++i) { const int row = i * 8 + (lane >> 3), ch = lane & 7;
          const u32x4 ov = *(const u32x4*)(stg + row * 64 + ch * 8);
          bf16_t* gp = Gw + (long)row * 1024 + ch * 8;
          const u32x4 gv = gvv[i]; u32x4 w;
#pragma unroll
          for (int e = 0; e < 4; ++e) w[e] = pk2(bflo(ov[e]) * bflo(gv[e]), bfhi(ov[e]) * bfhi(gv[e]));
          if (DRY) asm volatile("" :: "v"(w)); else *(u32x4*)gp = w; } }
    if (has_next) {
#pragma unroll
        for (int s = 0; s < 6; ++s) *(__attribute__((address_space(3))) bf16x8*)(qsp + s * 1024) = qn[s];
    }
    asm volatile("s_waitcnt lgkmcnt(0)\n\ts_barrier" ::: "memory");
#undef DMA_K
#undef DMA_V
#undef KLOAD2
#undef RESC
#undef ROT
#undef PKW
#undef PAF
#undef VFR
#undef PIN
#undef EX
#undef VRD
#undef QK
#undef QLD
#undef GAPA3
#undef GAPB
#undef STEP
#undef ENDW
}
#undef SBAR
#undef WAIT_BAR
#undef MX3
template <bool DRY>
__device__ __forceinline__ void phase(char* lds, const bf16_t* Q, const bf16_t* K, const bf16_t* KPE, const bf16_t* V, bf16_t* G, int vcu, int ncu, int wid) {
    for (int v = vcu; v < 256; v += ncu) {
        const int bh = v >> 2, s = v & 3;
        int s0 = 0;
#pragma unroll 1
        for (int i = 0; i < 4; ++i) { const int qb = (i == 0) ? s : (i == 1) ? 7 - s : (i == 2) ? 8 + s : 15 - s; const int nqb = (i == 0) ? 7 - s : (i == 1) ? 8 + s : 15 - s;
            unit<DRY>(bh >> 4, bh & 15, qb, Q, K, KPE, V, G, lds, wid, s0, i > 0, i < 3, nqb); }
        asm volatile("s_waitcnt vmcnt(0)" ::: "memory");
    }
}
}

namespace band {
constexpr int LW = 18176;
__device__ __forceinline__ int crow(int r, int hi) { return (r & 3) + 8 * (r >> 2) + 4 * hi; }
template <int OFF> __device__ __forceinline__ s16x4 tr_read(int vb) {
    s16x4 r; asm volatile("ds_read_b64_tr_b16 %0, %1 offset:%2" : "=&v"(r) : "v"(vb), "i"(OFF) : "memory"); return r;
}
struct BandPre { float tv[3]; bf16x8 qf[4]; bf16x8 k0[4]; };
__device__ __forceinline__ void item_prefetch(BandPre& P, const bf16_t* __restrict__ QKV, int b, int qcol, int kcol, int vcol, int dil, int res, int i0, const float* __restrict__ tabg) {
    const int lane = lane_id(), r32 = lane & 31, hi = lane >> 5;
    const long rowpitch = (long)dil * QKV_W;
    const bf16_t* base = QKV + ((long)b * S + res) * QKV_W;
#pragma unroll
    for (int i = 0; i < 3; ++i) { const int j = 190 - (lane + 64 * i); P.tv[i] = (j >= 0) ? tabg[j] : -INFINITY; }
    { const bf16_t* qp = base + (long)(i0 + r32) * rowpitch + qcol + 8 * hi;
#pragma unroll
      for (int s = 0; s < 4; ++s) P.qf[s] = *(const bf16x8*)(qp + 16 * s); }
    const int jk = (i0 >= 128) ? (i0 - 128) : i0;
    const char* sb = (const char*)base + (long)jk * rowpitch * 2 + (long)(kcol - vcol) * 2;
#pragma unroll
    for (int i = 0; i < 4; ++i) P.k0[i] = *(const bf16x8*)(sb + (unsigned)(((8 * i + (lane >> 3)) * (int)rowpitch + vcol + (lane & 7) * 8) * 2));
}
template <int MODE, bool DRY>
__device__ __forceinline__ void item(BandPre& P, const bf16_t* __restrict__ QKV, int b, int qcol, int kcol, int vcol, int dil, int res, int i0, float sink2,
                                     bf16_t* outp, long out_pitch, float* lsep, int lse_pitch, LAS unsigned char* wl,
                                     bool has_next, int n_b, int n_qcol, int n_kcol, int n_vcol, int n_dil, int n_res, int n_i0, const float* __restrict__ n_tabg) {
    const int lane = lane_id();
    const int r32 = lane & 31, hi = lane >> 5;
    const long rowpitch = (long)dil * QKV_W;
    const bf16_t* base = QKV + ((long)b * S + res) * QKV_W;
    LAS unsigned char* kl = wl + 8192;
    LAS float* tab = (LAS float*)(wl + 16384);
    LAS float* scr = (LAS float*)(wl + 16384 + 1536);
    float tv[3]; bf16x8 qf[4];
#pragma unroll
    for (int i = 0; i < 3; ++i) tv[i] = P.tv[i];
#pragma unroll
    for (int s = 0; s < 4; ++s) qf[s] = P.qf[s];
    const int kmin = (i0 >= 128) ? 0 : 4 - (i0 >> 5);
    bf16x8 kr[5][4], vr[5][4];
#pragma unroll
    for (int i = 0; i < 4; ++i) kr[0][i] = P.k0[i];
    unsigned voff[4];
#pragma unroll
    for (int i = 0; i < 4; ++i) voff[i] = (unsigned)(((8 * i + (lane >> 3)) * (int)rowpitch + vcol + (lane & 7) * 8) * 2);
    const long kdelta = (long)(kcol - vcol) * 2;
#pragma unroll
    for (int k = 1; k < 5; ++k) {
        const int jk = (k >= kmin) ? (i0 - 128 + 32 * k) : i0;
        const char* sb = (const char*)base + (long)jk * rowpitch * 2;
#pragma unroll
        for (int i = 0; i < 4; ++i) kr[k][i] = *(const bf16x8*)(sb + kdelta + voff[i]);
    }
#pragma unroll
    for (int k = 0; k < 5; ++k) {
        const int jk = (k >= kmin) ? (i0 - 128 + 32 * k) : i0;
        const char* sb = (const char*)base + (long)jk * rowpitch * 2;
#pragma unroll
        for (int i = 0; i < 4; ++i) vr[k][i] = *(const bf16x8*)(sb + voff[i]);
    }
    const int vst = ((lane & 7) >> 2) * 2048 + (lane >> 3) * 64 + (lane & 3) * 16;
    const int vb = (int)(uintptr_t)wl + (4 * hi + ((lane & 15) >> 2)) * 64 + ((lane >> 4) & 1) * 32 + (lane & 3) * 8;
    const int kst = (lane >> 3) * 128 + (((lane & 7) ^ ((lane >> 3) & 7)) << 4);
#pragma unroll
    for (int i = 0; i < 3; ++i) { tab[lane + 64 * i] = tv[i]; tab[192 + lane + 64 * i] = -INFINITY; }
    f32x16 p[5];
#pragma unroll
    for (int k = 0; k < 5; ++k) {
        LAS unsigned char* kb = kl + (k & 1) * 4096;
#pragma unroll
        for (int i = 0; i < 4; ++i) *(LAS bf16x8*)(kb + kst + i * 1024) = kr[k][i];
        const LAS float* tk = tab + ((k >= kmin) ? 0 : 192) + (31 - r32 + 32 * k);
        f32x16 acc;
#pragma unroll
        for (int r = 0; r < 16; ++r) acc[r] = tk[crow(r, hi)];
        bf16x8 ka[4];
#pragma unroll
        for (int s2 = 0; s2 < 4; ++s2) ka[s2] = *(const LAS bf16x8*)(kb + r32 * 128 + (((2 * s2 + hi) ^ (r32 & 7)) << 4));
        asm volatile("s_waitcnt lgkmcnt(0)" : "+v"(acc), "+v"(ka[0]), "+v"(ka[1]), "+v"(ka[2]), "+v"(ka[3]) :: "memory");
#pragma unroll
        for (int s2 = 0; s2 < 4; ++s2) acc = __builtin_amdgcn_mfma_f32_32x32x16_bf16(ka[s2], qf[s2], acc, 0, 0, 0);
        p[k] = acc;
    }
    u32x4 gv[4];
    if (MODE == 0) {
#pragma unroll
        for (int i = 0; i < 4; ++i) gv[i] = *(const u32x4*)(outp + (long)(i * 8 + (lane >> 3)) * out_pitch + (lane & 7) * 8);
    }
    float m = p[0][0];
#pragma unroll
    for (int k = 0; k < 5; ++k)
#pragma unroll
        for (int r = 0; r < 16; ++r) m = fmaxf(m, p[k][r]);
    { auto rr = __builtin_amdgcn_permlane32_swap(__float_as_uint(m), __float_as_uint(m), false, false); m = fmaxf(__uint_as_float(rr[0]), __uint_as_float(rr[1])); }
    if (MODE == 0) m = fmaxf(m, sink2);
    float l = 0.f;
#pragma unroll
    for (int k = 0; k < 5; ++k)
#pragma unroll
        for (int r = 0; r < 16; ++r) { p[k][r] = __builtin_amdgcn_exp2f(p[k][r] - m); l += p[k][r]; }
    { auto rr = __builtin_amdgcn_permlane32_swap(__float_as_uint(l), __float_as_uint(l), false, false); l = __uint_as_float(rr[0]) + __uint_as_float(rr[1]); }
    if (MODE == 0) l += __builtin_amdgcn_exp2f(sink2 - m);
    bf16x8 pa[5][2];
#pragma unroll
    for (int k = 0; k < 5; ++k) {
        u32x4 w;
        w.x = pk2(p[k][0], p[k][1]); w.y = pk2(p[k][2], p[k][3]); w.z = pk2(p[k][4], p[k][5]); w.w = pk2(p[k][6], p[k][7]); pa[k][0] = __builtin_bit_cast(bf16x8, w);
        w.x = pk2(p[k][8], p[k][9]); w.y = pk2(p[k][10], p[k][11]); w.z = pk2(p[k][12], p[k][13]); w.w = pk2(p[k][14], p[k][15]); pa[k][1] = __builtin_bit_cast(bf16x8, w);
    }
    if (has_next) item_prefetch(P, QKV, n_b, n_qcol, n_kcol, n_vcol, n_dil, n_res, n_i0, n_tabg);
    f32x16 o[2]; o[0] = f32x16{}; o[1] = f32x16{};
#pragma unroll
    for (int k = 0; k < 5; ++k) {
        const bf16x8 pa0 = pa[k][0], pa1 = pa[k][1];
        LAS unsigned char* vbuf = wl + (k & 1) * 4096;
#pragma unroll
        for (int i = 0; i < 4; ++i) *(LAS bf16x8*)(vbuf + vst + i * 512) = vr[k][i];
        asm volatile("s_waitcnt lgkmcnt(0)" ::: "memory");
        const int vbk = vb + (k & 1) * 4096;
        const s16x4 a0 = tr_read<0>(vbk), a1 = tr_read<512>(vbk), a2 = tr_read<1024>(vbk), a3 = tr_read<1536>(vbk);
        const s16x4 c0 = tr_read<2048>(vbk), c1 = tr_read<2048 + 512>(vbk), c2 = tr_read<2048 + 1024>(vbk), c3 = tr_read<2048 + 1536>(vbk);
        asm volatile("s_waitcnt lgkmcnt(0)" ::: "memory"); __builtin_amdgcn_sched_barrier(0);
#define PKV(L, H) (bf16x8){L[0], L[1], L[2], L[3], H[0], H[1], H[2], H[3]}
        o[0] = __builtin_amdgcn_mfma_f32_32x32x16_bf16(PKV(a0, a1), pa0, o[0], 0, 0, 0);
        o[0] = __builtin_amdgcn_mfma_f32_32x32x16_bf16(PKV(a2, a3), pa1, o[0], 0, 0, 0);
        o[1] = __builtin_amdgcn_mfma_f32_32x32x16_bf16(PKV(c0, c1), pa0, o[1], 0, 0, 0);
        o[1] = __builtin_amdgcn_mfma_f32_32x32x16_bf16(PKV(c2, c3), pa1, o[1], 0, 0, 0);
#undef PKV
    }
    const float rl = __builtin_amdgcn_rcpf(l);
    LAS unsigned char* stg = wl;
#pragma unroll
    for (int d0 = 0; d0 < 2; ++d0)
#pragma unroll
        for (int g = 0; g < 4; ++g) {
            u32x2 w; w.x = pk2(o[d0][4 * g] * rl, o[d0][4 * g + 1] * rl); w.y = pk2(o[d0][4 * g + 2] * rl, o[d0][4 * g + 3] * rl);
            *(LAS u32x2*)(stg + r32 * 144 + (32 * d0 + 8 * g + 4 * hi) * 2) = w;
        }
    asm volatile("s_waitcnt lgkmcnt(0)" ::: "memory");
#pragma unroll
    for (int i = 0; i < 4; ++i) {
        const int row = i * 8 + (lane >> 3), ch = lane & 7;
        const u32x4 ov = *(const LAS u32x4*)(stg + row * 144 + ch * 16);
        bf16_t* gp = outp + (long)row * out_pitch + ch * 8;
        if (MODE == 0) {
            u32x4 w;
#pragma unroll
            for (int e = 0; e < 4; ++e) w[e] = pk2(bflo(ov[e]) * bflo(gv[i][e]), bfhi(ov[e]) * bfhi(gv[i][e]));
            if (DRY) asm volatile("" :: "v"(w)); else *(u32x4*)gp = w;
        } else { if (DRY) asm volatile("" :: "v"(ov)); else *(u32x4*)gp = ov; }
    }
    if (MODE == 1 && !DRY) { if (hi == 0) lsep[(long)r32 * lse_pitch] = m + __builtin_amdgcn_logf(l); }
    asm volatile("s_waitcnt lgkmcnt(0)" ::: "memory");
}

template <bool DRY>
__device__ __forceinline__ void phase(LAS unsigned char* lds, const bf16_t* QKV, bf16_t* G, bf16_t* OC, float* LSE, const float* BT, const float* sinks, int vcu, int ncu, int wave, int lane) {
    LAS unsigned char* wl = lds + wave * LW;
    for (int u = vcu; u < 256; u += ncu) {
        const int b = u >> 6, h = (u >> 3) & 7, t0 = (u & 7) * 512;
#define B_ITEM_PARAMS(it_, dil_, res_, i0_, cfg_) const int cfg_ = (it_) >> 4, w_##cfg_ = (it_) & 15; const int dil_ = (cfg_ == 0) ? 1 : (cfg_ == 1) ? 4 : 16; \
            const int res_ = (cfg_ == 0) ? 0 : (cfg_ == 1) ? (w_##cfg_ & 3) : w_##cfg_; const int i0_ = t0 / dil_ + 32 * ((cfg_ == 0) ? w_##cfg_ : (cfg_ == 1) ? (w_##cfg_ >> 2) : 0)
        BandPre P;
        { B_ITEM_PARAMS(wave, dil, res, i0, cfg); item_prefetch(P, QKV, b, 768 + h * 64, 1280 + h * 64, 1792 + h * 64, dil, res, i0, BT + ((1 + cfg) * 8 + h) * 192); }
#define A_ITEM_PARAMS(ia_, g32_, ha_, ba_) const int id_##g32_ = u * 16 + (ia_), g32_ = id_##g32_ & 127, ha_ = (id_##g32_ >> 7) & 7, ba_ = id_##g32_ >> 10
#pragma unroll 1
        for (int it = wave; it < 48; it += 8) {
            B_ITEM_PARAMS(it, dil, res, i0, cfg);
            const bool nb_ = (it + 8 < 48);
            const int itn = nb_ ? it + 8 : it;
            B_ITEM_PARAMS(itn, ndil, nres, ni0, ncfg);
            A_ITEM_PARAMS(wave, ag32, aha, aba);
            const long tok0 = (long)b * S + res + (long)dil * i0;
            item<1, false>(P, QKV, b, 768 + h * 64, 1280 + h * 64, 1792 + h * 64, dil, res, i0, 0.f,
                    OC + (size_t)cfg * T * 512 + tok0 * 512 + h * 64, (long)dil * 512, LSE + (size_t)cfg * T * 8 + tok0 * 8 + h, dil * 8, wl,
                    true, nb_ ? b : aba, nb_ ? 768 + h * 64 : aha * 64, nb_ ? 1280 + h * 64 : 512 + (aha >> 2) * 64, nb_ ? 1792 + h * 64 : 640 + (aha >> 2) * 64,
                    nb_ ? ndil : 1, nb_ ? nres : 0, nb_ ? ni0 : ag32 * 32, nb_ ? BT + ((1 + ncfg) * 8 + h) * 192 : BT + aha * 192);
        }
#pragma unroll 1
        for (int ia = wave; ia < 16; ia += 8) {
            A_ITEM_PARAMS(ia, g32, ha, ba);
            const int ian = (ia + 8 < 16) ? ia + 8 : ia;
            A_ITEM_PARAMS(ian, ng32, nha, nba);
            const int kvh = ha >> 2, i0 = g32 * 32;
            item<0, DRY>(P, QKV, ba, ha * 64, 512 + kvh * 64, 640 + kvh * 64, 1, 0, i0, sinks[ha] * LOG2E,
                    G + ((long)ba * S + i0) * 1024 + ha * 64, 1024, nullptr, 0, wl,
                    ia + 8 < 16, nba, nha * 64, 512 + (nha >> 2) * 64, 640 + (nha >> 2) * 64, 1, 0, ng32 * 32, BT + nha * 192);
        }
        asm volatile("s_waitcnt vmcnt(0)" ::: "memory");
        __syncthreads();
        {
            const int tid = wave * 64 + lane_id();
#pragma unroll 1
            for (int i0 = 0; i0 < 8; i0 += 4) {
                float lse_[4][3]; u32x4 oc_[4][3], gv_[4];
#pragma unroll
                for (int j = 0; j < 4; ++j) {
                    const int e = tid + 512 * (i0 + j), tau = e >> 3, ch = e & 7;
                    const long tok = (long)b * S + t0 + tau;
#pragma unroll
                    for (int c = 0; c < 3; ++c) { lse_[j][c] = LSE[(size_t)c * T * 8 + tok * 8 + h]; oc_[j][c] = *(const u32x4*)(OC + (size_t)c * T * 512 + tok * 512 + h * 64 + ch * 8); }
                    gv_[j] = *(const u32x4*)(G + tok * 1024 + 512 + h * 64 + ch * 8);
                }
                asm volatile("" ::: "memory");
#pragma unroll
                for (int j = 0; j < 4; ++j) {
                    const int e = tid + 512 * (i0 + j), tau = e >> 3, ch = e & 7;
                    const long tok = (long)b * S + t0 + tau;
                    const float mx = fmaxf(lse_[j][0], fmaxf(lse_[j][1], lse_[j][2]));
                    float w0 = __builtin_amdgcn_exp2f(lse_[j][0] - mx), w1 = __builtin_amdgcn_exp2f(lse_[j][1] - mx), w2 = __builtin_amdgcn_exp2f(lse_[j][2] - mx);
                    const float rs = 1.f / (w0 + w1 + w2); w0 *= rs; w1 *= rs; w2 *= rs;
                    u32x4 wv;
#pragma unroll
                    for (int q = 0; q < 4; ++q) {
                        const float lo = w0 * bflo(oc_[j][0][q]) + w1 * bflo(oc_[j][1][q]) + w2 * bflo(oc_[j][2][q]), hv = w0 * bfhi(oc_[j][0][q]) + w1 * bfhi(oc_[j][1][q]) + w2 * bfhi(oc_[j][2][q]);
                        wv[q] = pk2(lo * bflo(gv_[j][q]), hv * bfhi(gv_[j][q]));
                    }
                    bf16_t* gp = G + tok * 1024 + 512 + h * 64 + ch * 8;
                    if (DRY) asm volatile("" :: "v"(wv)); else *(u32x4*)gp = wv;
                }
            }
        }
        __syncthreads();
    }
}
}

__global__ __launch_bounds__(256) void naive_ab_attn(const bf16_t* __restrict__ QKV, bf16_t* G, const float* __restrict__ BT, const float* __restrict__ sinks) {
    for (long idx = (long)blockIdx.x * 256 + threadIdx.x; idx < (long)T * 16; idx += (long)gridDim.x * 256) {
        const int hh = (int)(idx / T), t = (int)(idx % T), b = t / S, s = t % S;
        int qoff, koff, voff, ncfg, cfg0, h;
        if (hh < 8) { h = hh; qoff = h * 64; koff = 512 + (h >> 2) * 64; voff = 640 + (h >> 2) * 64; ncfg = 1; cfg0 = 0; }
        else { h = hh - 8; qoff = 768 + h * 64; koff = 1280 + h * 64; voff = 1792 + h * 64; ncfg = 3; cfg0 = 1; }
        bf16x8 q[8];
#pragma unroll
        for (int i = 0; i < 8; ++i) q[i] = *(const bf16x8*)(QKV + (size_t)t * QKV_W + qoff + 8 * i);
        float mx = (hh < 8) ? sinks[h] * LOG2E : -INFINITY;
        for (int c = 0; c < ncfg; ++c) {
            const int dil = (c == 0) ? 1 : ((c == 1) ? 4 : 16);
            const float* bt = BT + ((cfg0 + c) * 8 + h) * 192 + 31;
            for (int dl = 0; dl <= 128; ++dl) {
                const int j = s - dil * dl; if (j < 0) break;
                const bf16_t* kr = QKV + (size_t)(b * S + j) * QKV_W + koff;
                float sc = 0.f;
#pragma unroll
                for (int i = 0; i < 8; ++i) sc = dot8(q[i], *(const bf16x8*)(kr + 8 * i), sc);
                mx = fmaxf(mx, sc + bt[dl]);
            }
        }
        float l = (hh < 8) ? exp2f(sinks[h] * LOG2E - mx) : 0.f;
        float o[64];
#pragma unroll
        for (int d = 0; d < 64; ++d) o[d] = 0.f;
        for (int c = 0; c < ncfg; ++c) {
            const int dil = (c == 0) ? 1 : ((c == 1) ? 4 : 16);
            const float* bt = BT + ((cfg0 + c) * 8 + h) * 192 + 31;
            for (int dl = 0; dl <= 128; ++dl) {
                const int j = s - dil * dl; if (j < 0) break;
                const bf16_t* kr = QKV + (size_t)(b * S + j) * QKV_W + koff;
                const bf16_t* vr = QKV + (size_t)(b * S + j) * QKV_W + voff;
                float sc = 0.f;
#pragma unroll
                for (int i = 0; i < 8; ++i) sc = dot8(q[i], *(const bf16x8*)(kr + 8 * i), sc);
                const float p = exp2f(sc + bt[dl] - mx);
                l += p;
#pragma unroll
                for (int i = 0; i < 8; ++i) {
                    const u32x4 vv = __builtin_bit_cast(u32x4, *(const bf16x8*)(vr + 8 * i));
#pragma unroll
                    for (int e = 0; e < 4; ++e) { o[8 * i + 2 * e] = fmaf(p, bflo(vv[e]), o[8 * i + 2 * e]); o[8 * i + 2 * e + 1] = fmaf(p, bfhi(vv[e]), o[8 * i + 2 * e + 1]); }
                }
            }
        }
        const float rl = 1.f / l;
        bf16_t* gp = G + (size_t)t * DM + hh * 64;
#pragma unroll
        for (int i = 0; i < 8; ++i) {
            const u32x4 gv = *(const u32x4*)(gp + 8 * i); u32x4 w;
#pragma unroll
            for (int e = 0; e < 4; ++e) w[e] = pk2(o[8 * i + 2 * e] * rl * bflo(gv[e]), o[8 * i + 2 * e + 1] * rl * bfhi(gv[e]));
            *(u32x4*)(gp + 8 * i) = w;
        }
    }
}

__global__ __launch_bounds__(256) void naive_mla_attn(const bf16_t* __restrict__ Q, const bf16_t* __restrict__ K, const bf16_t* __restrict__ KPE, const bf16_t* __restrict__ V, bf16_t* G) {
    for (long idx = (long)blockIdx.x * 256 + threadIdx.x; idx < (long)T * 16; idx += (long)gridDim.x * 256) {
        const int h = (int)(idx / T), t = (int)(idx % T), b = t / S, s = t % S;
        bf16x8 q[12];
#pragma unroll
        for (int i = 0; i < 12; ++i) q[i] = *(const bf16x8*)(Q + (size_t)t * 1536 + h * 96 + 8 * i);
        float mx = -INFINITY, l = 0.f;
        float o[64];
#pragma unroll
        for (int d = 0; d < 64; ++d) o[d] = 0.f;
        for (int j = 0; j <= s; ++j) {
            const bf16_t* kr = K + (size_t)(b * S + j) * 1024 + h * 64;
            const bf16_t* pr = KPE + (size_t)(b * S + j) * 32;
            const bf16_t* vr = V + (size_t)(b * S + j) * 1024 + h * 64;
            float sc = 0.f;
#pragma unroll
            for (int i = 0; i < 8; ++i) sc = dot8(q[i], *(const bf16x8*)(kr + 8 * i), sc);
#pragma unroll
            for (int i = 0; i < 4; ++i) sc = dot8(q[8 + i], *(const bf16x8*)(pr + 8 * i), sc);
            if (sc > mx) {
                const float f = exp2f(mx - sc); l *= f;
#pragma unroll
                for (int d = 0; d < 64; ++d) o[d] *= f;
                mx = sc;
            }
            const float p = exp2f(sc - mx);
            l += p;
#pragma unroll
            for (int i = 0; i < 8; ++i) {
                const u32x4 vv = __builtin_bit_cast(u32x4, *(const bf16x8*)(vr + 8 * i));
#pragma unroll
                for (int e = 0; e < 4; ++e) { o[8 * i + 2 * e] = fmaf(p, bflo(vv[e]), o[8 * i + 2 * e]); o[8 * i + 2 * e + 1] = fmaf(p, bfhi(vv[e]), o[8 * i + 2 * e + 1]); }
            }
        }
        const float rl = 1.f / l;
        bf16_t* gp = G + (size_t)t * DM + h * 64;
#pragma unroll
        for (int i = 0; i < 8; ++i) {
            const u32x4 gv = *(const u32x4*)(gp + 8 * i); u32x4 w;
#pragma unroll
            for (int e = 0; e < 4; ++e) w[e] = pk2(o[8 * i + 2 * e] * rl * bflo(gv[e]), o[8 * i + 2 * e + 1] * rl * bfhi(gv[e]));
            *(u32x4*)(gp + 8 * i) = w;
        }
    }
}

#define XB_TMO      128
#define XB_XCNT(j)  (256  + 64 * (j))
#define XB_XSUB(j)  (1280 + 64 * (j))
#define XB_XGEN(j)  (2304 + 64 * (j))
#define XB_TOP      3328
#define XB_TOPGEN   3392
#define XCD_BAR_WORDS 3456
#define XB_SPIN_CAP (1u << 20)
__device__ __forceinline__ unsigned xb_ld(unsigned* p)              { return __hip_atomic_load(p, __ATOMIC_RELAXED, __HIP_MEMORY_SCOPE_AGENT); }
__device__ __forceinline__ unsigned xb_add(unsigned* p, unsigned v) { return __hip_atomic_fetch_add(p, v, __ATOMIC_RELAXED, __HIP_MEMORY_SCOPE_AGENT); }
__device__ __forceinline__ unsigned xb_xcc_id() { return (unsigned)__builtin_amdgcn_s_getreg((3 << 11) | 20) & 0xFu; }
#define XB_SPIN(cond, bar) do { unsigned _sp = 0; while (cond) { __builtin_amdgcn_s_sleep(1); \
    if ((++_sp & 255u) == 0u) { if (xb_ld(&(bar)[XB_TMO])) break; if (_sp > XB_SPIN_CAP) { atomicAdd(&(bar)[XB_TMO], 1u); break; } } } } while (0)
__device__ __forceinline__ void xcd_barrier_complete(unsigned* bar, unsigned x, unsigned G, unsigned& nloc, unsigned& nx) {
    unsigned sum, cnt, mine, sp = 0u;
    for (;;) {
        sum = 0u; cnt = 0u; mine = 0u;
#pragma unroll
        for (unsigned j = 0; j < 16; ++j) { const unsigned c = xb_ld(&bar[XB_XCNT(j)]); sum += c; cnt += (c > 0u) ? 1u : 0u; mine = (j == x) ? c : mine; }
        if (sum == G) break;
        __builtin_amdgcn_s_sleep(1);
        if ((++sp & 255u) == 0u) { if (xb_ld(&bar[XB_TMO])) break; if (sp > XB_SPIN_CAP) { atomicAdd(&bar[XB_TMO], 1u); break; } }
    }
    nloc = mine > 0u ? mine : 1u; nx = cnt > 0u ? cnt : 1u;
}
__device__ __forceinline__ void xcd_barrier(unsigned* bar, unsigned x, volatile LAS unsigned* st, unsigned G, int wave) {
    asm volatile("s_waitcnt vmcnt(0)" ::: "memory");
    __syncthreads();
    if (wave == 0) { if (lane_id() == 0) {
        __builtin_amdgcn_s_waitcnt(0);
        unsigned nloc = st[0], nx = st[1];
        if (nloc == 0u) { xcd_barrier_complete(bar, x, G, nloc, nx); st[0] = nloc; st[1] = nx; }
        const unsigned old = xb_add(&bar[XB_XSUB(x)], 1u);
        const unsigned gen = old / nloc;
        if (old + 1u == (gen + 1u) * nloc) {
            __builtin_amdgcn_fence(__ATOMIC_RELEASE, "agent");
            asm volatile("s_waitcnt vmcnt(0)" ::: "memory");
            const unsigned og = xb_add(&bar[XB_TOP], 1u);
            const unsigned tg = og / nx;
            if (og + 1u == (tg + 1u) * nx) xb_add(&bar[XB_TOPGEN], 1u);
            else XB_SPIN(xb_ld(&bar[XB_TOP]) / nx == tg, bar);
            xb_add(&bar[XB_XGEN(x)], 1u);
            __builtin_amdgcn_fence(__ATOMIC_ACQUIRE, "agent");
            asm volatile("s_waitcnt vmcnt(0)" ::: "memory");
        } else {
            XB_SPIN(xb_ld(&bar[XB_XGEN(x)]) == gen, bar);
            __builtin_amdgcn_fence(__ATOMIC_ACQUIRE, "agent");
            asm volatile("s_waitcnt vmcnt(0)" ::: "memory");
        }
    } }
    __syncthreads();
}

constexpr int N_PHASES = 16;
constexpr int LDS_BYTES = 147456;
enum PhaseKind { PK_PRO = 0, PK_ABIN, PK_ABATT, PK_OUT, PK_CIN, PK_CQKV, PK_CATT, PK_FIN };
__host__ __device__ constexpr int phase_kind(int p) {
    return p == 0 ? PK_PRO : p == 15 ? PK_FIN : (p == 1 || p == 8) ? PK_ABIN : (p == 2 || p == 9) ? PK_ABATT : (p == 3 || p == 10 || p == 7 || p == 14) ? PK_OUT
         : (p == 4 || p == 11) ? PK_CIN : (p == 5 || p == 12) ? PK_CQKV : PK_CATT;
}
__host__ __device__ constexpr int phase_layer(int p) { return p <= 3 ? 0 : p <= 7 ? 1 : p <= 10 ? 2 : 3; }

__host__ __device__ inline Gemm make_gemm(const Args& a, int p, int which) {
    unsigned char* ws = a.ws; const int kind = phase_kind(p), layer = phase_layer(p), li = layer >> 1;
    const bf16_t* XB = (const bf16_t*)(ws + WS_XB); const bf16_t* Gb = (const bf16_t*)(ws + WS_G);
    if (kind == PK_ABIN) return Gemm{XB, (const bf16_t*)(ws + W_ABIN) + (size_t)li * AB_IN * DM, T, AB_IN, DM, 0};
    if (kind == PK_OUT) return Gemm{Gb, (const bf16_t*)(ws + ((layer & 1) ? W_COUT : W_ABOUT)) + (size_t)li * DM * DM, T, DM, DM, 0};
    if (kind == PK_CIN) return Gemm{XB, (const bf16_t*)(ws + W_CIN) + (size_t)li * C_INP * DM, T, C_INP, DM, 0};
    if (which == 0) return Gemm{(const bf16_t*)(ws + WS_CQ), (const bf16_t*)(ws + W_CQB) + (size_t)li * 1536 * 256, T, 1536, 256, 0};
    return Gemm{(const bf16_t*)(ws + WS_CKV), (const bf16_t*)(ws + W_CKVB) + (size_t)li * 2048 * 128, T, 2048, 128, 0};
}
__host__ __device__ inline EpiABin make_epi_abin(const Args& a) { return EpiABin{(bf16_t*)(a.ws + WS_QKV), (bf16_t*)(a.ws + WS_G), (const float*)(a.ws + WS_SSQ)}; }
__host__ __device__ inline EpiOut make_epi_out(const Args& a, int p) { (void)p; return EpiOut{(bf16_t*)(a.ws + WS_XB), (unsigned char*)a.out, (float*)(a.ws + WS_SSQ)}; }
__host__ __device__ inline EpiCin make_epi_cin(const Args& a) {
    return EpiCin{(bf16_t*)(a.ws + WS_CQ), (bf16_t*)(a.ws + WS_CKV), (bf16_t*)(a.ws + WS_KPE), (bf16_t*)(a.ws + WS_G), (const float*)(a.ws + WS_SSQ),
                  (float*)(a.ws + WS_SSQQ), (float*)(a.ws + WS_SSQKV), (const float*)(a.ws + WS_ROPE), 0, 0}; }
__host__ __device__ inline EpiQ make_epi_q(const Args& a) { return EpiQ{(bf16_t*)(a.ws + WS_Q), (const float*)(a.ws + WS_SSQQ), (const float*)(a.ws + WS_ROPE)}; }
__host__ __device__ inline EpiKV make_epi_kv(const Args& a) { return EpiKV{(bf16_t*)(a.ws + WS_K), (bf16_t*)(a.ws + WS_V), (const float*)(a.ws + WS_SSQKV)}; }

__global__ void __launch_bounds__(512, 2) fwd(Args a) {
    extern __shared__ __attribute__((aligned(16))) unsigned char lds_raw[];
    LAS unsigned char* lds = (LAS unsigned char*)lds_raw;
    const int G = gridDim.x, bx = blockIdx.x;
    const int vcu = (G % 8 == 0) ? (bx % 8) * (G / 8) + bx / 8 : bx;
    const int wave = __builtin_amdgcn_readfirstlane(threadIdx.x >> 6);
    volatile LAS unsigned* bst = (volatile LAS unsigned*)(lds + LDS_BYTES - 64);
    unsigned* barw = (unsigned*)(a.ws + WS_CTL) + 1024;
    const unsigned xcc = xb_xcc_id();
    if (wave == 0) { if (lane_id() == 0) { bst[0] = 0u; bst[1] = 0u; (void)xb_add(&barw[XB_XCNT(xcc)], 1u); } }
    __syncthreads();
#if defined(PROBE_KIND) && PROBE_KIND == 7
#define GRID_SYNC() do { for (int rb_ = 0; rb_ < 1 + PROBE_N; ++rb_) xcd_barrier(barw, xcc, bst, (unsigned)G, wave); } while (0)
#else
#define GRID_SYNC() xcd_barrier(barw, xcc, bst, (unsigned)G, wave)
#endif
    int p0 = a.ph_lo;
    if (p0 == 0 && a.ph_hi > 0) {
        int lane = lane_id(); asm volatile("" : "+v"(lane));
        for (int rep_ = 0; rep_ < PROBE_REPS(PK_PRO, true); ++rep_) { prologue<0>(a, lds, vcu * 8 + wave, G * 8, lane, wave); __syncthreads(); }
        if (a.ph_hi == 1) { prologue<3>(a, lds, vcu * 8 + wave, G * 8, lane, wave); __syncthreads(); }
        p0 = 1;
    }
    const int p1 = a.ph_hi < 15 ? a.ph_hi : 15;
    const bool fuse_fin = (a.ph_hi == 16 && G == (T / BM) * (DM / BM));
    for (int p = p0; p < p1; ++p) {
        if (p > a.ph_lo) GRID_SYNC();
#define WS_HERE(w) __attribute__((address_space(1))) unsigned char* w##_g = (__attribute__((address_space(1))) unsigned char*)a.ws; asm volatile("" : "+s"(w##_g)); unsigned char* w = (unsigned char*)w##_g
        const int kind = phase_kind(p), layer = phase_layer(p), li = layer >> 1;
        if (kind == PK_CQKV) {
#if FAST_GEMM
            for (int rep_ = 0; rep_ < PROBE_REPS(PK_CQKV, true); ++rep_) {
            if (G == 256) {
                int vcu_o = vcu; asm volatile("" : "+s"(vcu_o));
#define vcu vcu_o
                const int ox_ = vcu >> 5, oj_ = vcu & 31, ojj_ = oj_ - 16, opm_ = ox_ * 8 + ((oj_ & 15) >> 1);
                const bool otA_ = oj_ < 16;
                { WS_HERE(ws); const Gemm g{(const bf16_t*)(ws + WS_XB), (const bf16_t*)(ws + W_CIN) + (size_t)li * C_INP * DM + (size_t)1024 * DM, T, 512, DM, 0};
                  const ListOrder so{opm_ * 2 + (oj_ & 1), otA_ ? 1 : 0, 2};
                  gemm_phase<EpiCin, ListOrder, true, true>(lds, g, so, EpiCin{(bf16_t*)(ws + WS_CQ), (bf16_t*)(ws + WS_CKV), (bf16_t*)(ws + WS_KPE), (bf16_t*)(ws + WS_G), (const float*)(ws + WS_SSQ),
                      (float*)(ws + WS_SSQQ), (float*)(ws + WS_SSQKV), (const float*)(ws + WS_ROPE), 4, 0}, wave); }
                { WS_HERE(ws); const Gemm g{(const bf16_t*)(ws + WS_CQ), (const bf16_t*)(ws + W_CQB) + (size_t)li * 1536 * 256, T, 1536, 256, 0};
                  const ListOrder so{otA_ ? opm_ * 6 + (oj_ & 1) : opm_ * 6 + 2 + 2 * (ojj_ & 1), otA_ ? 1 : 2, 6};
                  gemm_phase<EpiQ, ListOrder, true, true>(lds, g, so, EpiQ{(bf16_t*)(ws + WS_Q), (const float*)(ws + WS_SSQQ), (const float*)(ws + WS_ROPE)}, wave); }
                { WS_HERE(ws); const Gemm g{(const bf16_t*)(ws + WS_CKV), (const bf16_t*)(ws + W_CKVB) + (size_t)li * 2048 * 128, T, 2048, 128, 0};
                  const ListOrder so{otA_ ? 0 : opm_ * 8 + 4 * (ojj_ & 1), otA_ ? 0 : 4, 8};
                  gemm_phase<EpiKV, ListOrder, true, true>(lds, g, so, EpiKV{(bf16_t*)(ws + WS_K), (bf16_t*)(ws + WS_V), (const float*)(ws + WS_SSQKV)}, wave); }
#undef vcu
            } else {
            { WS_HERE(ws); const Gemm g{(const bf16_t*)(ws + WS_CQ), (const bf16_t*)(ws + W_CQB) + (size_t)li * 1536 * 256, T, 1536, 256, 0}; StaticOrder so; so.init(T, 1536, G, bx);
              gemm_phase<EpiQ, StaticOrder, true, true>(lds, g, so, EpiQ{(bf16_t*)(ws + WS_Q), (const float*)(ws + WS_SSQQ), (const float*)(ws + WS_ROPE)}, wave); }
            { WS_HERE(ws); const Gemm g{(const bf16_t*)(ws + WS_CKV), (const bf16_t*)(ws + W_CKVB) + (size_t)li * 2048 * 128, T, 2048, 128, 0}; StaticOrder so; so.init(T, 2048, G, bx);
              gemm_phase<EpiKV, StaticOrder, true, true>(lds, g, so, EpiKV{(bf16_t*)(ws + WS_K), (bf16_t*)(ws + WS_V), (const float*)(ws + WS_SSQKV)}, wave); }
            }
            }
#endif
        }
#if FAST_GEMM
        else if (kind == PK_ABIN) for (int rep_ = 0; rep_ < PROBE_REPS(PK_ABIN, true); ++rep_) { WS_HERE(ws);
            const bool split_tail = (p == 8 && G == 256);
            const int ncol = split_tail ? 12 * BM : AB_IN;
            const Gemm g{(const bf16_t*)(ws + WS_XB), (const bf16_t*)(ws + W_ABIN) + (size_t)li * AB_IN * DM, T, ncol, DM, 0}; StaticOrder so; so.init(T, ncol, G, bx);
            gemm_phase<EpiABin, StaticOrder, true, true>(lds, g, so, EpiABin{(bf16_t*)(ws + WS_QKV), (bf16_t*)(ws + WS_G), (const float*)(ws + WS_SSQ)}, wave);
            if (split_tail) { if ((vcu & 31) < 16) { WS_HERE(ws2);
                const int hpm = (vcu >> 5) * 8 + ((vcu & 31) >> 1), half = vcu & 1;
                const Gemm g2{(const bf16_t*)(ws2 + WS_XB), (const bf16_t*)(ws2 + W_ABIN) + (size_t)li * AB_IN * DM + (size_t)(12 * BM + half * 128) * DM, T, BM, DM, 0};
                const ListOrder so2{hpm, 1, 1};
                gemm_phase<EpiABinHalf, ListOrder, true, true, true>(lds, g2, so2, EpiABinHalf{(bf16_t*)(ws2 + WS_G), (const float*)(ws2 + WS_SSQ), half * 128, 0}, wave); } }
            if (rep_ == 0 && a.ph_lo == 0 && (p == 1 || (p == 8 && a.ph_hi > 8))) {
                const int nfull = (T / BM) * (AB_IN / BM) / G, rem = (T / BM) * (AB_IN / BM) - nfull * G;
                const bool some_idle = (rem > 0 && rem < G);
                if (!some_idle || bx >= rem) {
                    int lane = lane_id(); asm volatile("" : "+v"(lane));
                    const int cgw = some_idle ? (bx - rem) * 8 + wave : vcu * 8 + wave, cn = some_idle ? (G - rem) * 8 : G * 8;
                    if (p == 1) prologue<3>(a, lds, cgw, cn, lane, wave);
                }
                __syncthreads();
            } }
        else if (kind == PK_OUT && p == 14 && fuse_fin) { WS_HERE(ws); const Gemm g{(const bf16_t*)(ws + WS_G), (const bf16_t*)(ws + W_COUT) + (size_t)li * DM * DM, T, DM, DM, 0}; StaticOrder so; so.init(T, DM, G, bx);
            gemm_phase<EpiOutFin, StaticOrder, true, true>(lds, g, so, EpiOutFin{(const bf16_t*)(ws + WS_XB), (const unsigned char*)a.out, a.out, (float*)(ws + WS_SSQ), (unsigned*)(ws + WS_FCNT), a.final_norm}, wave); }
        else if (kind == PK_OUT) for (int rep_ = 0; rep_ < PROBE_REPS(PK_OUT, layer == 0); ++rep_) { WS_HERE(ws); const Gemm g{(const bf16_t*)(ws + WS_G), (const bf16_t*)(ws + ((layer & 1) ? W_COUT : W_ABOUT)) + (size_t)li * DM * DM, T, DM, DM, 0}; StaticOrder so; so.init(T, DM, G, bx);
            gemm_phase<EpiOut, StaticOrder, true, true>(lds, g, so, EpiOut{(bf16_t*)(ws + WS_XB), (unsigned char*)a.out, (float*)(ws + WS_SSQ)}, wave); }
        else if (kind == PK_CIN) for (int rep_ = 0; rep_ < PROBE_REPS(PK_CIN, true); ++rep_) { WS_HERE(ws);
            const int ncin = (G == 256) ? 1024 : C_INP;
            const Gemm g{(const bf16_t*)(ws + WS_XB), (const bf16_t*)(ws + W_CIN) + (size_t)li * C_INP * DM, T, ncin, DM, 0}; StaticOrder so; so.init(T, ncin, G, bx);
            gemm_phase<EpiCin, StaticOrder, true, true>(lds, g, so, EpiCin{(bf16_t*)(ws + WS_CQ), (bf16_t*)(ws + WS_CKV), (bf16_t*)(ws + WS_KPE), (bf16_t*)(ws + WS_G), (const float*)(ws + WS_SSQ),
                  (float*)(ws + WS_SSQQ), (float*)(ws + WS_SSQKV), (const float*)(ws + WS_ROPE), 0, 0}, wave); }
#endif
#if FAST_MLA
        else if (kind == PK_CATT) { WS_HERE(ws);
            PROBE_DRY_REPS(PK_CATT, (mla2::phase<true>((char*)lds_raw, (const bf16_t*)(ws + WS_Q), (const bf16_t*)(ws + WS_K), (const bf16_t*)(ws + WS_KPE), (const bf16_t*)(ws + WS_V), (bf16_t*)(ws + WS_G), vcu, G, wave)));
            mla2::phase<false>((char*)lds_raw, (const bf16_t*)(ws + WS_Q), (const bf16_t*)(ws + WS_K), (const bf16_t*)(ws + WS_KPE), (const bf16_t*)(ws + WS_V), (bf16_t*)(ws + WS_G), vcu, G, wave); }
#endif
#if FAST_BAND
        else if (kind == PK_ABATT) { WS_HERE(ws); int lane = lane_id(); asm volatile("" : "+v"(lane));
            PROBE_DRY_REPS(PK_ABATT, (band::phase<true>(lds, (const bf16_t*)(ws + WS_QKV), (bf16_t*)(ws + WS_G), (bf16_t*)(ws + WS_OC), (float*)(ws + WS_LSE), (const float*)(ws + WS_BT), a.ab_sinks + li * 8, vcu, G, wave, lane)));
            band::phase<false>(lds, (const bf16_t*)(ws + WS_QKV), (bf16_t*)(ws + WS_G), (bf16_t*)(ws + WS_OC), (float*)(ws + WS_LSE), (const float*)(ws + WS_BT), a.ab_sinks + li * 8, vcu, G, wave, lane); }
#endif
    }
    if (a.ph_hi == 16 && !(fuse_fin && a.ph_lo <= 14)) {
        if (15 > a.ph_lo) GRID_SYNC();
        int lane = lane_id(); asm volatile("" : "+v"(lane));
        final_norm_phase(a, vcu * 8 + wave, G * 8, lane);
    }
}

extern "C" void kernel_launch(void* const* d_in, const int* in_sizes, int n_in, void* d_out, int out_size, void* d_ws, size_t ws_size, hipStream_t stream) {
    static int grid = 0;
    if (grid == 0) {
        if (n_in != 14 || in_sizes[0] != T * DM || out_size != T * DM || ws_size < WS_END) {
            fprintf(stderr, "kernel_launch: unexpected shapes: n_in %d in0 %d out %d ws %zu (need >= %zu)\n", n_in, n_in > 0 ? in_sizes[0] : -1, out_size, ws_size, (size_t)WS_END);
            grid = -1; return; }
        int dev = 0, cus = 0, per_cu = 0;
        hipGetDevice(&dev); hipDeviceGetAttribute(&cus, hipDeviceAttributeMultiprocessorCount, dev);
        if (hipFuncSetAttribute((const void*)fwd, hipFuncAttributeMaxDynamicSharedMemorySize, LDS_BYTES) != hipSuccess) { fprintf(stderr, "kernel_launch: hipFuncSetAttribute failed\n"); grid = -1; return; }
        hipOccupancyMaxActiveBlocksPerMultiprocessor(&per_cu, (const void*)fwd, 512, LDS_BYTES);
        if (per_cu < 1) { fprintf(stderr, "kernel_launch: occupancy query says %d blocks per CU\n", per_cu); per_cu = 1; }
        (void)hipGetLastError();
        grid = cus;
        if (grid * 8 < (T / BM) * (AB_IN / BM)) { fprintf(stderr, "kernel_launch: %d CUs: more than 8 GEMM units per workgroup (row-scale table)\n", cus); grid = -1; return; }
    }
    if (grid < 0) return;
    Args a{};
    a.x = (const float*)d_in[0]; a.pos = (const int*)d_in[1]; a.norm_w = (const float*)d_in[2]; a.rel_bias = (const float*)d_in[3];
    a.ab_w_in = (const float*)d_in[4]; a.ab_sinks = (const float*)d_in[5]; a.ab_w_out = (const float*)d_in[6]; a.c_w_in = (const float*)d_in[7];
    a.c_q_norm = (const float*)d_in[8]; a.c_w_qb = (const float*)d_in[9]; a.c_kv_norm = (const float*)d_in[10]; a.c_w_kvb = (const float*)d_in[11];
    a.c_w_out = (const float*)d_in[12]; a.final_norm = (const float*)d_in[13];
    a.out = (float*)d_out; a.ws = (unsigned char*)d_ws;
    unsigned char* ws = (unsigned char*)d_ws;
    int lo = -1;
    auto flush = [&](int hi) {
        if (lo >= 0 && hi > lo) {
            a.ph_lo = lo; a.ph_hi = hi;
            (void)hipMemsetAsync((unsigned char*)d_ws + WS_CTL, 0, 65536, stream);
            hipLaunchKernelGGL(fwd, dim3(grid), dim3(512), LDS_BYTES, stream, a);
            hipError_t e = hipPeekAtLastError();
            if (e != hipSuccess) fprintf(stderr, "kernel_launch: launch of phases [%d,%d) failed: %s\n", lo, hi, hipGetErrorString(e));
        }
        lo = -1;
    };
    for (int p = 0; p < N_PHASES; ++p) {
        const int kind = phase_kind(p), li = phase_layer(p) >> 1;
        bool in_fwd = true;
        const bool gemm_kind = (kind == PK_ABIN || kind == PK_OUT || kind == PK_CIN || kind == PK_CQKV);
        if (!FAST_GEMM && gemm_kind) {
            flush(p);
            if (kind == PK_ABIN) hipLaunchKernelGGL(naive_gemm_k<EpiABin>, dim3(2048), dim3(256), 0, stream, make_gemm(a, p, 0), make_epi_abin(a));
            else if (kind == PK_OUT) hipLaunchKernelGGL(naive_gemm_k<EpiOut>, dim3(2048), dim3(256), 0, stream, make_gemm(a, p, 0), make_epi_out(a, p));
            else if (kind == PK_CIN) hipLaunchKernelGGL(naive_gemm_k<EpiCin>, dim3(2048), dim3(256), 0, stream, make_gemm(a, p, 0), make_epi_cin(a));
            else { hipLaunchKernelGGL(naive_gemm_k<EpiQ>, dim3(2048), dim3(256), 0, stream, make_gemm(a, p, 0), make_epi_q(a));
                   hipLaunchKernelGGL(naive_gemm_k<EpiKV>, dim3(2048), dim3(256), 0, stream, make_gemm(a, p, 1), make_epi_kv(a)); }
            in_fwd = (kind == PK_CQKV);
        } else if (kind == PK_ABATT && !FAST_BAND) {
            flush(p);
            hipLaunchKernelGGL(naive_ab_attn, dim3(1024), dim3(256), 0, stream, (const bf16_t*)(ws + WS_QKV), (bf16_t*)(ws + WS_G), (const float*)(ws + WS_BT), a.ab_sinks + li * 8);
            in_fwd = false;
        } else if (kind == PK_CATT && !FAST_MLA) {
            flush(p);
            hipLaunchKernelGGL(naive_mla_attn, dim3(1024), dim3(256), 0, stream, (const bf16_t*)(ws + WS_Q), (const bf16_t*)(ws + WS_K), (const bf16_t*)(ws + WS_KPE), (const bf16_t*)(ws + WS_V), (bf16_t*)(ws + WS_G));
            in_fwd = false;
        }
        if (in_fwd && lo < 0) lo = p;
        if (!in_fwd) lo = -1;
    }
    flush(N_PHASES);
}
```

Measured before the change: 1.295 ms.

## Localize grid barriers to XCD pairs/octets and stagger per-batch workspace layout

Replaces some full-grid barriers between phases with narrower barriers: an octet barrier across 32 workgroups at certain phase seams, and a pair-of-XCD barrier for later phases. These apply only when a runtime check confirms the workgroup-to-XCC mapping is consistent. The workspace is also rearranged so each batch's intermediates sit in their own 32 MiB region at staggered offsets, keeping dependent data local to the workgroups that produce it. Smaller changes rework the global barrier protocol, use nontemporal loads for weights and x, and use a cheaper SiLU. The risks are correctness hazards if the localized barriers miss a real cross-batch dependency, plus extra pointer arithmetic in the epilogues.

```diff
diff --git a/kernel.hip b/kernel.hip
--- a/kernel.hip
+++ b/kernel.hip
@@ -33,6 +33,9 @@
 
 constexpr size_t MiB = 1u << 20;
 constexpr size_t WS_CTL = 0;
+constexpr size_t WS_OXCC = 61440;
+constexpr size_t WS_OBAR = 62464;
+constexpr size_t WS_PBAR = 65536;
 constexpr size_t WS_FCNT = 32768;
 constexpr size_t WS_SSQ = 1 * MiB;
 constexpr size_t WS_SSQQ = 2 * MiB;
@@ -51,16 +54,19 @@
 constexpr size_t WS_XB = 38 * MiB;
 constexpr size_t WS_G = 70 * MiB;
 constexpr size_t WS_R = 102 * MiB;
+constexpr size_t RGN = 32 * MiB;
 constexpr size_t WS_QKV = WS_R;
-constexpr size_t WS_OC = WS_R + 72 * MiB;
-constexpr size_t WS_LSE = WS_OC + 48 * MiB;
+constexpr size_t WS_OC = WS_R + 18 * MiB;
+constexpr size_t WS_LSE = WS_R + 30 * MiB;
 constexpr size_t WS_CQ = WS_R;
-constexpr size_t WS_CKV = WS_R + 8 * MiB;
-constexpr size_t WS_KPE = WS_R + 12 * MiB;
-constexpr size_t WS_Q = WS_R + 13 * MiB;
-constexpr size_t WS_K = WS_Q + 48 * MiB;
-constexpr size_t WS_V = WS_K + 32 * MiB;
-constexpr size_t WS_END = WS_V + 32 * MiB;
+constexpr size_t WS_CKV = WS_R + 2 * MiB;
+constexpr size_t WS_KPE = WS_R + 3 * MiB;
+constexpr size_t WS_Q = WS_R + 4 * MiB;
+constexpr size_t WS_K = WS_R + 16 * MiB;
+constexpr size_t WS_V = WS_R + 24 * MiB;
+constexpr size_t WS_END = WS_R + 4 * RGN;
+constexpr long D_QKV = (long)(RGN / 2) - 4096L * 2304, D_CQ = (long)(RGN / 2) - 4096L * 256, D_CKV = (long)(RGN / 2) - 4096L * 128, D_KPE = (long)(RGN / 2) - 4096L * 32,
+               D_Q = (long)(RGN / 2) - 4096L * 1536, D_KV = (long)(RGN / 2) - 4096L * 1024, D_OC = (long)(RGN / 2) - 4096L * 512, D_LSE = (long)(RGN / 4) - 4096L * 8;
 static_assert(WS_END <= 256 * MiB, "workspace");
 
 typedef unsigned short bf16_t;
@@ -76,7 +82,7 @@
 __device__ __forceinline__ float bflo(unsigned w) { return __uint_as_float(w << 16); }
 __device__ __forceinline__ float bfhi(unsigned w) { return __uint_as_float(w & 0xffff0000u); }
 __device__ __forceinline__ float bf2f(bf16_t h) { return __uint_as_float((unsigned)h << 16); }
-__device__ __forceinline__ float silu_f(float v) { return v / (1.f + __expf(-v)); }
+__device__ __forceinline__ float silu_f(float v) { return v * __builtin_amdgcn_rcpf(1.f + __builtin_amdgcn_exp2f(v * -LOG2E)); }
 __device__ __forceinline__ float dot8(bf16x8 a, bf16x8 b, float acc) {
     const u32x4 ua = __builtin_bit_cast(u32x4, a), ub = __builtin_bit_cast(u32x4, b);
 #pragma unroll
@@ -107,8 +113,8 @@
 };
 
 struct ListOrder {
-    int first, cnt, nN;
-    __device__ bool next(int i, Unit& u) const { if (i >= cnt) return false; const int L = first + i; u.pm = L / nN; u.pn = L - u.pm * nN; return true; }
+    int first, cnt, nN, stride = 1;
+    __device__ bool next(int i, Unit& u) const { if (i >= cnt) return false; const int L = first + i * stride; u.pm = L / nN; u.pn = L - u.pm * nN; return true; }
     __device__ __forceinline__ void a_ready(const Unit&) const {}
     __device__ __forceinline__ void done(const Unit&) const {}
 };
@@ -159,10 +165,11 @@
 }
 struct EpiABin {
     static constexpr bool PERM = true, AFTER_DRAIN = false;
-    bf16_t* QKV; bf16_t* G; const float* ssq;
+    bf16_t* QKV0; bf16_t* G; const float* ssq;
     static constexpr int RS_KIND = 16; __device__ __forceinline__ const float* rs_ptr() const { return ssq; } __device__ __forceinline__ float rs_inv() const { return 1.f / 1024.f; }
     template <bool LRS = false>
     __device__ __forceinline__ void operator()(const f32x4 (&acc)[2][2][4][2], const Unit& u, int wr, int wc, int fr, int fq, const LAS float* rst = nullptr) const {
+        bf16_t* QKV = QKV0 + (long)(u.pm >> 4) * D_QKV;
         const int pn = u.pn;
         const int mode = (pn >= 9) ? 2 : ((pn < 2 || pn == 3 || pn == 4) ? 1 : 0);
         const int row0 = u.pm * BM + wr * 64 + fr;
@@ -336,10 +343,11 @@
 };
 struct EpiCin {
     static constexpr bool PERM = false, AFTER_DRAIN = false;
-    bf16_t* CQ; bf16_t* CKV; bf16_t* KPE; bf16_t* G; const float* ssq; float* ssqq; float* ssqkv; const float* rope; int pn_off, pad;
+    bf16_t* CQ0; bf16_t* CKV0; bf16_t* KPE0; bf16_t* G; const float* ssq; float* ssqq; float* ssqkv; const float* rope; int pn_off, pad;
     static constexpr int RS_KIND = 16; __device__ __forceinline__ const float* rs_ptr() const { return ssq; } __device__ __forceinline__ float rs_inv() const { return 1.f / 1024.f; }
     template <bool LRS = false>
     __device__ __forceinline__ void operator()(const f32x4 (&acc)[2][2][4][2], const Unit& u, int wr, int wc, int fr, int fq, const LAS float* rst = nullptr) const {
+        bf16_t* CQ = CQ0 + (long)(u.pm >> 4) * D_CQ; bf16_t* CKV = CKV0 + (long)(u.pm >> 4) * D_CKV; bf16_t* KPE = KPE0 + (long)(u.pm >> 4) * D_KPE;
         const int pn = u.pn + pn_off;
         const int row0 = u.pm * BM + wr * 64 + fr;
         float rs[2][4]; if (LRS) lds_rowscales(rst, wr, fr, 1.f, rs); else load_rowscales16(ssq, row0, fq, 1.f, rs);
@@ -414,10 +422,11 @@
 };
 struct EpiQ {
     static constexpr bool PERM = false, AFTER_DRAIN = false;
-    bf16_t* Q; const float* ssqq; const float* rope;
+    bf16_t* Q0; const float* ssqq; const float* rope;
     static constexpr int RS_KIND = 4; __device__ __forceinline__ const float* rs_ptr() const { return ssqq; } __device__ __forceinline__ float rs_inv() const { return 1.f / 256.f; }
     template <bool LRS = false>
     __device__ __forceinline__ void operator()(const f32x4 (&acc)[2][2][4][2], const Unit& u, int wr, int wc, int fr, int fq, const LAS float* rst = nullptr) const {
+        bf16_t* Q = Q0 + (long)(u.pm >> 4) * D_Q;
         const int pn = u.pn;
         const int row0 = u.pm * BM + wr * 64 + fr;
         float rq[2][4]; if (LRS) lds_rowscales(rst, wr, fr, CQ_C, rq); else load_rowscales4(ssqq, row0, 1.f / 256.f, CQ_C, rq);
@@ -464,10 +473,11 @@
 };
 struct EpiKV {
     static constexpr bool PERM = true, AFTER_DRAIN = false;
-    bf16_t* K; bf16_t* V; const float* ssqkv;
+    bf16_t* K0; bf16_t* V0; const float* ssqkv;
     static constexpr int RS_KIND = 4; __device__ __forceinline__ const float* rs_ptr() const { return ssqkv; } __device__ __forceinline__ float rs_inv() const { return 1.f / 128.f; }
     template <bool LRS = false>
     __device__ __forceinline__ void operator()(const f32x4 (&acc)[2][2][4][2], const Unit& u, int wr, int wc, int fr, int fq, const LAS float* rst = nullptr) const {
+        bf16_t* K = K0 + (long)(u.pm >> 4) * D_KV; bf16_t* V = V0 + (long)(u.pm >> 4) * D_KV;
         const int row0 = u.pm * BM + wr * 64 + fr;
         float rk[2][4]; if (LRS) lds_rowscales(rst, wr, fr, 1.f, rk); else load_rowscales4(ssqkv, row0, 1.f / 128.f, 1.f, rk);
 #pragma unroll
@@ -502,7 +512,7 @@
                 for (int m = 0; m < 4; ++m)
 #pragma unroll
                     for (int n = 0; n < 2; ++n) acc[a][b][m][n] = (f32x4){0.f, 0.f, 0.f, 0.f};
-        const bf16_t* Ab = g.A + (size_t)(u.pm * BM + wr * 64 + fr) * K;
+        const bf16_t* Ab = g.A + (size_t)(u.pm * BM + wr * 64 + fr) * K + (long)(u.pm >> 4) * (g.pad / 2);
         const bf16_t* Bb = g.Bt + (size_t)(u.pn * BM + wc * 32) * K;
 #pragma unroll 1
         for (int k0 = 0; k0 < K; k0 += 8) {
@@ -571,7 +581,7 @@
 #pragma unroll
                 for (int n = 0; n < 2; ++n) acc[a][b][m][n] = (f32x4){0.f, 0.f, 0.f, 0.f};
     bf16x8 At[4][2], B0[2][2], B1[2][2];
-    const char* cA = (const char*)g.A + (size_t)cur.pm * tstep; const char* cB = (const char*)g.Bt + (size_t)cur.pn * tstep;
+    const char* cA = (const char*)g.A + (size_t)cur.pm * tstep + (long)(cur.pm >> 4) * g.pad; const char* cB = (const char*)g.Bt + (size_t)cur.pn * tstep;
     S.a_ready(cur);
     constexpr int RS_MAXU = 8, RS_Q = (Epi::RS_KIND == 16) ? 4 : 1;
     unsigned rs_off_ = 8 * HTB; asm volatile("" : "+s"(rs_off_));
@@ -606,7 +616,7 @@
     }
     for (;;) {
         const bool has_next = S.next(ui + 1, nxt);
-        const char* nA = has_next ? (const char*)g.A + (size_t)nxt.pm * tstep : cA; const char* nB = has_next ? (const char*)g.Bt + (size_t)nxt.pn * tstep : cB;
+        const char* nA = has_next ? (const char*)g.A + (size_t)nxt.pm * tstep + (long)(nxt.pm >> 4) * g.pad : cA; const char* nB = has_next ? (const char*)g.Bt + (size_t)nxt.pn * tstep : cB;
         for (int t = 0; t < nt; t += 2) {
             const bool last = (t == nt - 2);
             const char* a1 = cA + (size_t)(t + 1) * kstep;
@@ -679,7 +689,7 @@
     if (c.srcn0 >= 0) {
         const float* p = c.W + (size_t)(c.k0 + r8) * c.N + c.srcn0 + 4 * c8;
 #pragma unroll
-        for (int r = 0; r < 8; ++r) v[r] = *(const f32x4*)(p + (size_t)(8 * r) * c.N);
+        for (int r = 0; r < 8; ++r) v[r] = __builtin_nontemporal_load((const f32x4*)(p + (size_t)(8 * r) * c.N));
     } else {
 #pragma unroll
         for (int r = 0; r < 8; ++r) v[r] = (f32x4){0.f, 0.f, 0.f, 0.f};
@@ -749,7 +759,7 @@
     f32x4 nx[4]; int npos = 0;
     if (PART == 0) { if (gw < T) {
 #pragma unroll
-        for (int j = 0; j < 4; ++j) nx[j] = ((const f32x4*)(a.x + (size_t)gw * DM) + lane)[64 * j];
+        for (int j = 0; j < 4; ++j) nx[j] = __builtin_nontemporal_load((const f32x4*)(a.x + (size_t)gw * DM) + lane + 64 * j);
         npos = a.pos[gw];
     } }
     {
@@ -791,7 +801,7 @@
     f32x4 nb[4]; int nposb = 0;
     if (gw + NGW < T) {
 #pragma unroll
-        for (int j = 0; j < 4; ++j) nb[j] = ((const f32x4*)(a.x + (size_t)(gw + NGW) * DM) + lane)[64 * j];
+        for (int j = 0; j < 4; ++j) nb[j] = __builtin_nontemporal_load((const f32x4*)(a.x + (size_t)(gw + NGW) * DM) + lane + 64 * j);
         nposb = a.pos[gw + NGW];
     }
     for (int row = gw; row < T; row += 2 * NGW) {
@@ -800,7 +810,7 @@
         for (int j = 0; j < 4; ++j) v4[j] = nx[j];
         if (row + 2 * NGW < T) {
 #pragma unroll
-            for (int j = 0; j < 4; ++j) nx[j] = ((const f32x4*)(a.x + (size_t)(row + 2 * NGW) * DM) + lane)[64 * j];
+            for (int j = 0; j < 4; ++j) nx[j] = __builtin_nontemporal_load((const f32x4*)(a.x + (size_t)(row + 2 * NGW) * DM) + lane + 64 * j);
             npos = a.pos[row + 2 * NGW];
         }
         asm volatile("" ::: "memory");
@@ -811,7 +821,7 @@
             for (int j = 0; j < 4; ++j) v4[j] = nb[j];
             if (row + 3 * NGW < T) {
 #pragma unroll
-                for (int j = 0; j < 4; ++j) nb[j] = ((const f32x4*)(a.x + (size_t)(row + 3 * NGW) * DM) + lane)[64 * j];
+                for (int j = 0; j < 4; ++j) nb[j] = __builtin_nontemporal_load((const f32x4*)(a.x + (size_t)(row + 3 * NGW) * DM) + lane + 64 * j);
                 nposb = a.pos[row + 3 * NGW];
             }
             asm volatile("" ::: "memory");
@@ -1070,7 +1080,8 @@
         int s0 = 0;
 #pragma unroll 1
         for (int i = 0; i < 4; ++i) { const int qb = (i == 0) ? s : (i == 1) ? 7 - s : (i == 2) ? 8 + s : 15 - s; const int nqb = (i == 0) ? 7 - s : (i == 1) ? 8 + s : 15 - s;
-            unit<DRY>(bh >> 4, bh & 15, qb, Q, K, KPE, V, G, lds, wid, s0, i > 0, i < 3, nqb); }
+            const long bq = bh >> 4;
+            unit<DRY>(bh >> 4, bh & 15, qb, Q + bq * D_Q, K + bq * D_KV, KPE + bq * D_KPE, V + bq * D_KV, G, lds, wid, s0, i > 0, i < 3, nqb); }
         asm volatile("s_waitcnt vmcnt(0)" ::: "memory");
     }
 }
@@ -1231,10 +1242,11 @@
 }
 
 template <bool DRY>
-__device__ __forceinline__ void phase(LAS unsigned char* lds, const bf16_t* QKV, bf16_t* G, bf16_t* OC, float* LSE, const float* BT, const float* sinks, int vcu, int ncu, int wave, int lane) {
+__device__ __forceinline__ void phase(LAS unsigned char* lds, const bf16_t* QKV0, bf16_t* G, bf16_t* OC0, float* LSE0, const float* BT, const float* sinks, int vcu, int ncu, int wave, int lane) {
     LAS unsigned char* wl = lds + wave * LW;
     for (int u = vcu; u < 256; u += ncu) {
         const int b = u >> 6, h = (u >> 3) & 7, t0 = (u & 7) * 512;
+        const bf16_t* QKV = QKV0 + (long)b * D_QKV; bf16_t* OC = OC0 + (long)b * D_OC; float* LSE = LSE0 + (long)b * D_LSE;
 #define B_ITEM_PARAMS(it_, dil_, res_, i0_, cfg_) const int cfg_ = (it_) >> 4, w_##cfg_ = (it_) & 15; const int dil_ = (cfg_ == 0) ? 1 : (cfg_ == 1) ? 4 : 16; \
             const int res_ = (cfg_ == 0) ? 0 : (cfg_ == 1) ? (w_##cfg_ & 3) : w_##cfg_; const int i0_ = t0 / dil_ + 32 * ((cfg_ == 0) ? w_##cfg_ : (cfg_ == 1) ? (w_##cfg_ >> 2) : 0)
         BandPre P;
@@ -1249,7 +1261,7 @@
             A_ITEM_PARAMS(wave, ag32, aha, aba);
             const long tok0 = (long)b * S + res + (long)dil * i0;
             item<1, false>(P, QKV, b, 768 + h * 64, 1280 + h * 64, 1792 + h * 64, dil, res, i0, 0.f,
-                    OC + (size_t)cfg * T * 512 + tok0 * 512 + h * 64, (long)dil * 512, LSE + (size_t)cfg * T * 8 + tok0 * 8 + h, dil * 8, wl,
+                    OC + (size_t)cfg * S * 512 + tok0 * 512 + h * 64, (long)dil * 512, LSE + (size_t)cfg * S * 8 + tok0 * 8 + h, dil * 8, wl,
                     true, nb_ ? b : aba, nb_ ? 768 + h * 64 : aha * 64, nb_ ? 1280 + h * 64 : 512 + (aha >> 2) * 64, nb_ ? 1792 + h * 64 : 640 + (aha >> 2) * 64,
                     nb_ ? ndil : 1, nb_ ? nres : 0, nb_ ? ni0 : ag32 * 32, nb_ ? BT + ((1 + ncfg) * 8 + h) * 192 : BT + aha * 192);
         }
@@ -1275,7 +1287,7 @@
                     const int e = tid + 512 * (i0 + j), tau = e >> 3, ch = e & 7;
                     const long tok = (long)b * S + t0 + tau;
 #pragma unroll
-                    for (int c = 0; c < 3; ++c) { lse_[j][c] = LSE[(size_t)c * T * 8 + tok * 8 + h]; oc_[j][c] = *(const u32x4*)(OC + (size_t)c * T * 512 + tok * 512 + h * 64 + ch * 8); }
+                    for (int c = 0; c < 3; ++c) { lse_[j][c] = LSE[(size_t)c * S * 8 + tok * 8 + h]; oc_[j][c] = *(const u32x4*)(OC + (size_t)c * S * 512 + tok * 512 + h * 64 + ch * 8); }
                     gv_[j] = *(const u32x4*)(G + tok * 1024 + 512 + h * 64 + ch * 8);
                 }
                 asm volatile("" ::: "memory");
@@ -1438,23 +1450,36 @@
         __builtin_amdgcn_s_waitcnt(0);
         unsigned nloc = st[0], nx = st[1];
         if (nloc == 0u) { xcd_barrier_complete(bar, x, G, nloc, nx); st[0] = nloc; st[1] = nx; }
+        asm volatile("buffer_inv sc1" ::: "memory");
         const unsigned old = xb_add(&bar[XB_XSUB(x)], 1u);
         const unsigned gen = old / nloc;
         if (old + 1u == (gen + 1u) * nloc) {
             __builtin_amdgcn_fence(__ATOMIC_RELEASE, "agent");
             asm volatile("s_waitcnt vmcnt(0)" ::: "memory");
-            const unsigned og = xb_add(&bar[XB_TOP], 1u);
-            const unsigned tg = og / nx;
-            if (og + 1u == (tg + 1u) * nx) xb_add(&bar[XB_TOPGEN], 1u);
-            else XB_SPIN(xb_ld(&bar[XB_TOP]) / nx == tg, bar);
+            (void)xb_add(&bar[XB_TOP], 1u);
+            XB_SPIN(xb_ld(&bar[XB_TOP]) < (gen + 1u) * nx, bar);
+            (void)xb_add(&bar[XB_TOPGEN], 1u);
             xb_add(&bar[XB_XGEN(x)], 1u);
-            __builtin_amdgcn_fence(__ATOMIC_ACQUIRE, "agent");
             asm volatile("s_waitcnt vmcnt(0)" ::: "memory");
         } else {
             XB_SPIN(xb_ld(&bar[XB_XGEN(x)]) == gen, bar);
-            __builtin_amdgcn_fence(__ATOMIC_ACQUIRE, "agent");
             asm volatile("s_waitcnt vmcnt(0)" ::: "memory");
         }
+    } }
+    __syncthreads();
+}
+
+__device__ __forceinline__ void octet_barrier(unsigned* ctr, unsigned* bar, volatile LAS unsigned* st, int wave) {
+    asm volatile("s_waitcnt vmcnt(0)" ::: "memory");
+    __syncthreads();
+    if (wave == 0) { if (lane_id() == 0) {
+        __builtin_amdgcn_s_waitcnt(0);
+        const unsigned n = st[3], target = (n + 1u) * 32u;
+        asm volatile("buffer_inv sc1" ::: "memory");
+        (void)xb_add(ctr, 1u);
+        XB_SPIN(xb_ld(ctr) < target, bar);
+        asm volatile("s_waitcnt vmcnt(0)" ::: "memory");
+        st[3] = n + 1u;
     } }
     __syncthreads();
 }
@@ -1474,8 +1499,8 @@
     if (kind == PK_ABIN) return Gemm{XB, (const bf16_t*)(ws + W_ABIN) + (size_t)li * AB_IN * DM, T, AB_IN, DM, 0};
     if (kind == PK_OUT) return Gemm{Gb, (const bf16_t*)(ws + ((layer & 1) ? W_COUT : W_ABOUT)) + (size_t)li * DM * DM, T, DM, DM, 0};
     if (kind == PK_CIN) return Gemm{XB, (const bf16_t*)(ws + W_CIN) + (size_t)li * C_INP * DM, T, C_INP, DM, 0};
-    if (which == 0) return Gemm{(const bf16_t*)(ws + WS_CQ), (const bf16_t*)(ws + W_CQB) + (size_t)li * 1536 * 256, T, 1536, 256, 0};
-    return Gemm{(const bf16_t*)(ws + WS_CKV), (const bf16_t*)(ws + W_CKVB) + (size_t)li * 2048 * 128, T, 2048, 128, 0};
+    if (which == 0) return Gemm{(const bf16_t*)(ws + WS_CQ), (const bf16_t*)(ws + W_CQB) + (size_t)li * 1536 * 256, T, 1536, 256, (int)(D_CQ * 2)};
+    return Gemm{(const bf16_t*)(ws + WS_CKV), (const bf16_t*)(ws + W_CKVB) + (size_t)li * 2048 * 128, T, 2048, 128, (int)(D_CKV * 2)};
 }
 __host__ __device__ inline EpiABin make_epi_abin(const Args& a) { return EpiABin{(bf16_t*)(a.ws + WS_QKV), (bf16_t*)(a.ws + WS_G), (const float*)(a.ws + WS_SSQ)}; }
 __host__ __device__ inline EpiOut make_epi_out(const Args& a, int p) { (void)p; return EpiOut{(bf16_t*)(a.ws + WS_XB), (unsigned char*)a.out, (float*)(a.ws + WS_SSQ)}; }
@@ -1494,7 +1519,9 @@
     volatile LAS unsigned* bst = (volatile LAS unsigned*)(lds + LDS_BYTES - 64);
     unsigned* barw = (unsigned*)(a.ws + WS_CTL) + 1024;
     const unsigned xcc = xb_xcc_id();
-    if (wave == 0) { if (lane_id() == 0) { bst[0] = 0u; bst[1] = 0u; (void)xb_add(&barw[XB_XCNT(xcc)], 1u); } }
+    if (wave == 0) { if (lane_id() == 0) { bst[0] = 0u; bst[1] = 0u; bst[3] = 0u; bst[5] = 0u; bst[8] = 0u; bst[9] = 0u; bst[6] = (G == 256 && a.ph_lo == 0 && a.ph_hi == 16) ? 1u : 0u; (void)xb_add(&barw[XB_XCNT(xcc)], 1u);
+        (void)xb_add((unsigned*)(a.ws + WS_PBAR + ((bx & 7) >> 1) * 16384) + XB_XCNT(xcc), 1u);
+        __hip_atomic_store((unsigned*)(a.ws + WS_OXCC) + bx, xcc + 1u, __ATOMIC_RELAXED, __HIP_MEMORY_SCOPE_AGENT); } }
     __syncthreads();
 #if defined(PROBE_KIND) && PROBE_KIND == 7
 #define GRID_SYNC() do { for (int rb_ = 0; rb_ < 1 + PROBE_N; ++rb_) xcd_barrier(barw, xcc, bst, (unsigned)G, wave); } while (0)
@@ -1511,7 +1538,21 @@
     const int p1 = a.ph_hi < 15 ? a.ph_hi : 15;
     const bool fuse_fin = (a.ph_hi == 16 && G == (T / BM) * (DM / BM));
     for (int p = p0; p < p1; ++p) {
-        if (p > a.ph_lo) GRID_SYNC();
+        const bool oct_seam = FAST_GEMM && G == 256 && a.ph_lo == 0 && (p == 4 || p == 5 || p == 8 || p == 11 || p == 12);
+        if (p > a.ph_lo) {
+            if (oct_seam && __builtin_amdgcn_readfirstlane((int)bst[5]) != 0) octet_barrier((unsigned*)(a.ws + WS_OBAR) + (bx & 7) * 64, barw, bst, wave);
+            else {
+                const bool pair_ = FAST_GEMM && FAST_MLA && FAST_BAND && p >= 3 && __builtin_amdgcn_readfirstlane((int)bst[6]) != 0;
+                unsigned* sb_ = pair_ ? (unsigned*)(a.ws + WS_PBAR + ((bx & 7) >> 1) * 16384) : barw;
+                xcd_barrier(sb_, xcc, pair_ ? bst + 8 : bst, pair_ ? 64u : (unsigned)G, wave);
+            } }
+        if (p == 1 && a.ph_lo == 0 && G == 256) {
+            if (wave == 0) { const int ln_ = lane_id(); bool ok_ = true;
+                for (int j_ = 0; j_ < 4; ++j_) { const int b_ = ln_ + 64 * j_; const unsigned v_ = __hip_atomic_load((unsigned*)(a.ws + WS_OXCC) + b_, __ATOMIC_RELAXED, __HIP_MEMORY_SCOPE_AGENT), r_ = __hip_atomic_load((unsigned*)(a.ws + WS_OXCC) + (b_ & 7), __ATOMIC_RELAXED, __HIP_MEMORY_SCOPE_AGENT); ok_ = ok_ && (v_ == r_) && (v_ != 0u); }
+                const bool all_ = __all(ok_);
+                if (ln_ == 0) bst[5] = all_ ? 1u : 0u; }
+            __syncthreads();
+        }
 #define WS_HERE(w) __attribute__((address_space(1))) unsigned char* w##_g = (__attribute__((address_space(1))) unsigned char*)a.ws; asm volatile("" : "+s"(w##_g)); unsigned char* w = (unsigned char*)w##_g
         const int kind = phase_kind(p), layer = phase_layer(p), li = layer >> 1;
         if (kind == PK_CQKV) {
@@ -1526,17 +1567,17 @@
                   const ListOrder so{opm_ * 2 + (oj_ & 1), otA_ ? 1 : 0, 2};
                   gemm_phase<EpiCin, ListOrder, true, true>(lds, g, so, EpiCin{(bf16_t*)(ws + WS_CQ), (bf16_t*)(ws + WS_CKV), (bf16_t*)(ws + WS_KPE), (bf16_t*)(ws + WS_G), (const float*)(ws + WS_SSQ),
                       (float*)(ws + WS_SSQQ), (float*)(ws + WS_SSQKV), (const float*)(ws + WS_ROPE), 4, 0}, wave); }
-                { WS_HERE(ws); const Gemm g{(const bf16_t*)(ws + WS_CQ), (const bf16_t*)(ws + W_CQB) + (size_t)li * 1536 * 256, T, 1536, 256, 0};
-                  const ListOrder so{otA_ ? opm_ * 6 + (oj_ & 1) : opm_ * 6 + 2 + 2 * (ojj_ & 1), otA_ ? 1 : 2, 6};
+                { WS_HERE(ws); const Gemm g{(const bf16_t*)(ws + WS_CQ), (const bf16_t*)(ws + W_CQB) + (size_t)li * 1536 * 256, T, 1536, 256, (int)(D_CQ * 2)};
+                  const ListOrder so{otA_ ? opm_ * 6 + (oj_ & 1) : opm_ * 6 + 2 + (ojj_ & 1), otA_ ? 1 : 2, 6, 2};
                   gemm_phase<EpiQ, ListOrder, true, true>(lds, g, so, EpiQ{(bf16_t*)(ws + WS_Q), (const float*)(ws + WS_SSQQ), (const float*)(ws + WS_ROPE)}, wave); }
-                { WS_HERE(ws); const Gemm g{(const bf16_t*)(ws + WS_CKV), (const bf16_t*)(ws + W_CKVB) + (size_t)li * 2048 * 128, T, 2048, 128, 0};
+                { WS_HERE(ws); const Gemm g{(const bf16_t*)(ws + WS_CKV), (const bf16_t*)(ws + W_CKVB) + (size_t)li * 2048 * 128, T, 2048, 128, (int)(D_CKV * 2)};
                   const ListOrder so{otA_ ? 0 : opm_ * 8 + 4 * (ojj_ & 1), otA_ ? 0 : 4, 8};
                   gemm_phase<EpiKV, ListOrder, true, true>(lds, g, so, EpiKV{(bf16_t*)(ws + WS_K), (bf16_t*)(ws + WS_V), (const float*)(ws + WS_SSQKV)}, wave); }
 #undef vcu
             } else {
-            { WS_HERE(ws); const Gemm g{(const bf16_t*)(ws + WS_CQ), (const bf16_t*)(ws + W_CQB) + (size_t)li * 1536 * 256, T, 1536, 256, 0}; StaticOrder so; so.init(T, 1536, G, bx);
+            { WS_HERE(ws); const Gemm g{(const bf16_t*)(ws + WS_CQ), (const bf16_t*)(ws + W_CQB) + (size_t)li * 1536 * 256, T, 1536, 256, (int)(D_CQ * 2)}; StaticOrder so; so.init(T, 1536, G, bx);
               gemm_phase<EpiQ, StaticOrder, true, true>(lds, g, so, EpiQ{(bf16_t*)(ws + WS_Q), (const float*)(ws + WS_SSQQ), (const float*)(ws + WS_ROPE)}, wave); }
-            { WS_HERE(ws); const Gemm g{(const bf16_t*)(ws + WS_CKV), (const bf16_t*)(ws + W_CKVB) + (size_t)li * 2048 * 128, T, 2048, 128, 0}; StaticOrder so; so.init(T, 2048, G, bx);
+            { WS_HERE(ws); const Gemm g{(const bf16_t*)(ws + WS_CKV), (const bf16_t*)(ws + W_CKVB) + (size_t)li * 2048 * 128, T, 2048, 128, (int)(D_CKV * 2)}; StaticOrder so; so.init(T, 2048, G, bx);
               gemm_phase<EpiKV, StaticOrder, true, true>(lds, g, so, EpiKV{(bf16_t*)(ws + WS_K), (bf16_t*)(ws + WS_V), (const float*)(ws + WS_SSQKV)}, wave); }
             }
             }
@@ -1618,7 +1659,7 @@
     auto flush = [&](int hi) {
         if (lo >= 0 && hi > lo) {
             a.ph_lo = lo; a.ph_hi = hi;
-            (void)hipMemsetAsync((unsigned char*)d_ws + WS_CTL, 0, 65536, stream);
+            (void)hipMemsetAsync((unsigned char*)d_ws + WS_CTL, 0, 131072, stream);
             hipLaunchKernelGGL(fwd, dim3(grid), dim3(512), LDS_BYTES, stream, a);
             hipError_t e = hipPeekAtLastError();
             if (e != hipSuccess) fprintf(stderr, "kernel_launch: launch of phases [%d,%d) failed: %s\n", lo, hi, hipGetErrorString(e));
```

Measured after the change: 1.208 ms. 6.7% less time.
